# Kernel optimization log

Measured on AMD Instinct MI355X. Metric: run time of the kernel, lower is better.

The kernel has to match this reference:

```python
"""Two layers of a bidirectional hybrid diffusion / flow-matching backbone over latent tokens with a context prefix.

Per layer (sandwich RMSNorm around every sub-layer, adaLN shift/scale/gate from SiLU(c) or SiLU(c_ctx)):
  half-step SwiGLU FFN (residual weight 1/2)
  parallel head groups {Mamba-2 SSD | RG-LRU | HGRN2 | retention} reading the same normalised input,
    one combined input projection whose columns are partitioned among the groups,
    outputs concatenated over groups into one output projection
  half-step SwiGLU FFN (residual weight 1/2)
Context tokens pass through the same weights, are modulated by c_ctx and read only context tokens.
Every recurrent mixer runs a forward and a backward scan (separate decay / gate parameters where the
source model has learned ones); each latent scan starts from the final context state of its direction.

Inputs: x (BATCH, SEQ, D_MODEL), c (BATCH, D_MODEL), ctx (BATCH, CTX_LEN, D_MODEL), c_ctx (D_MODEL,),
per-layer weights stacked on a leading DEPTH axis.
Output: latent stream (BATCH, SEQ, D_MODEL).
"""
import math, functools
import jax, jax.numpy as jnp
from jax import lax

D_MODEL = 2048
BATCH = 4
SEQ = 2048
DEPTH = 2

GRID_W = 64
CTX_LEN = 256
N_MOD = 9
D_FF = 5632
CONV_W = 4
EPS = 1e-6
D_MIX = D_MODEL

SSD_WIDTH = D_MIX // 4
SSD_HEADDIM = 64
SSD_HEADS = SSD_WIDTH // SSD_HEADDIM
SSD_GROUPS = 2
SSD_STATE = 64
SSD_CHUNK = 128
SSD_XBC = SSD_WIDTH + 2 * SSD_GROUPS * SSD_STATE
LRU_WIDTH = D_MIX // 4
LRU_BLOCKS = 8
LRU_BLOCK_DIM = LRU_WIDTH // LRU_BLOCKS
LRU_C = 8.0
HGRN_WIDTH = D_MIX // 4
HGRN_HEADDIM = 128
HGRN_HEADS = HGRN_WIDTH // HGRN_HEADDIM
HGRN_CHUNK = 16
RET_WIDTH = D_MIX // 4
RET_V_DIM = 128
RET_HEADS = RET_WIDTH // RET_V_DIM
RET_QK_DIM = RET_V_DIM // 2
RET_CHUNK = 128
ROPE_BASE = 10000.0

SSD_COLS = SSD_WIDTH + SSD_XBC + 2 * SSD_HEADS
LRU_COLS = 2 * LRU_WIDTH
HGRN_COLS = 5 * HGRN_WIDTH
RET_COLS = 2 * RET_HEADS * RET_QK_DIM + 2 * RET_WIDTH
IN_COLS = SSD_COLS + LRU_COLS + HGRN_COLS + RET_COLS

F32 = jnp.float32


def rmsnorm(x, g=None):
    xf = x.astype(F32)
    y = xf * lax.rsqrt(jnp.mean(xf * xf, axis=-1, keepdims=True) + EPS)
    if g is not None:
        y = y * g.astype(F32)
    return y.astype(x.dtype)


def dwconv(x, w, b):
    '''Centred depthwise conv over time. x (B, T, C), w (CONV_W, C), b (C,); padding (1, 2).'''
    y = lax.conv_general_dilated(
        x, w.astype(x.dtype)[:, None, :], window_strides=(1,),
        padding=[((CONV_W - 1) // 2, CONV_W // 2)],
        dimension_numbers=('NWC', 'WIO', 'NWC'), feature_group_count=x.shape[-1])
    return y + b.astype(x.dtype)


def rope_1d(x, pos):
    half = x.shape[-1] // 2
    inv = ROPE_BASE ** (-jnp.arange(half, dtype=F32) / half)
    ang = pos.astype(F32)[:, None] * inv[None, :]
    cos, sin = jnp.cos(ang)[:, None, :], jnp.sin(ang)[:, None, :]
    x1, x2 = x[..., :half], x[..., half:]
    return jnp.concatenate([x1 * cos - x2 * sin, x1 * sin + x2 * cos], axis=-1)


def rope_2d(x, rows, cols):
    '''Axial rotary: first half of head dim rotated by grid row, second half by grid column.'''
    h = x.shape[-1] // 2
    return jnp.concatenate([rope_1d(x[..., :h], rows), rope_1d(x[..., h:], cols)], axis=-1)


def linear_scan(a, b, h0):
    '''h_t = a_t * h_{t-1} + b_t over axis 1; a, b (B, T, C), h0 (B, C).'''
    def comb(l, r):
        return (l[0] * r[0], r[0] * l[1] + r[1])
    a_cum, b_cum = lax.associative_scan(comb, (a, b), axis=1)
    h = a_cum * h0[:, None, :] + b_cum
    return h, h[:, -1]


def scalar_decay_chunks(q, k, v, log_a, s0, chunk):
    '''Chunkwise linear recurrence with per-head scalar decay.
    S_t = a_t S_{t-1} + k_t^T v_t, y_t = q_t S_t.
    q, k (B, T, H, N); v (B, T, H, P); log_a (B, T, H); s0 (B, H, N, P).'''
    Bn, T, H, N = q.shape
    P = v.shape[-1]
    nc = T // chunk
    qc = q.reshape(Bn, nc, chunk, H, N)
    kc = k.reshape(Bn, nc, chunk, H, N)
    vc = v.reshape(Bn, nc, chunk, H, P)
    cum = jnp.cumsum(log_a.astype(F32).reshape(Bn, nc, chunk, H), axis=2)
    tri = jnp.tril(jnp.ones((chunk, chunk), bool))[:, :, None]
    diff = cum[:, :, :, None, :] - cum[:, :, None, :, :]
    decay = jnp.where(tri, jnp.exp(jnp.where(tri, diff, 0.0)), 0.0)
    scores = jnp.einsum('bcthn,bcshn->bctsh', qc, kc) * decay
    y = jnp.einsum('bctsh,bcshp->bcthp', scores, vc)
    last = cum[:, :, -1]
    u = jnp.einsum('bcshn,bcshp->bchnp', kc * jnp.exp(last[:, :, None] - cum)[..., None], vc)

    def step(s, inp):
        g, uc = inp
        return g[..., None, None] * s + uc, s

    s_fin, s_in = lax.scan(step, s0, (jnp.moveaxis(jnp.exp(last), 1, 0), jnp.moveaxis(u, 1, 0)))
    y = y + jnp.einsum('bcthn,bchnp->bcthp', qc * jnp.exp(cum)[..., None], jnp.moveaxis(s_in, 0, 1))
    return y.reshape(Bn, T, H, P), s_fin


def vector_decay_chunks(q, k, v, log_f, s0, chunk):
    '''Chunkwise gated linear recurrence with per-key-channel decay.
    S_t = diag(f_t) S_{t-1} + k_t^T v_t, o_t = q_t S_t.
    q, k, log_f (B, T, H, K); v (B, T, H, V); s0 (B, H, K, V).'''
    Bn, T, H, K = q.shape
    V = v.shape[-1]
    nc = T // chunk
    qc = q.reshape(Bn, nc, chunk, H, K)
    kc = k.reshape(Bn, nc, chunk, H, K)
    vc = v.reshape(Bn, nc, chunk, H, V)
    cum = jnp.cumsum(log_f.astype(F32).reshape(Bn, nc, chunk, H, K), axis=2)
    tri = jnp.tril(jnp.ones((chunk, chunk), bool))[:, :, None, None]
    diff = cum[:, :, :, None] - cum[:, :, None, :]
    decay = jnp.where(tri, jnp.exp(jnp.where(tri, diff, 0.0)), 0.0)
    scores = jnp.einsum('bcthk,bcshk,bctshk->bctsh', qc, kc, decay)
    y = jnp.einsum('bctsh,bcshv->bcthv', scores, vc)
    last = cum[:, :, -1]
    u = jnp.einsum('bcshk,bcshv->bchkv', kc * jnp.exp(last[:, :, None] - cum), vc)

    def step(s, inp):
        g, uc = inp
        return g[..., None] * s + uc, s

    s_fin, s_in = lax.scan(step, s0, (jnp.moveaxis(jnp.exp(last), 1, 0), jnp.moveaxis(u, 1, 0)))
    y = y + jnp.einsum('bcthk,bchkv->bcthv', qc * jnp.exp(cum), jnp.moveaxis(s_in, 0, 1))
    return y.reshape(Bn, T, H, V), s_fin


def bidir_scan(scan, ctx_args, lat_args, s0, reverse):
    '''One direction: scan the context alone from s0, then the latent tokens from the final context state.'''
    if reverse:
        ctx_args = tuple(jnp.flip(t, axis=1) for t in ctx_args)
        lat_args = tuple(jnp.flip(t, axis=1) for t in lat_args)
    y_c, s_c = scan(*ctx_args, s0)
    y_l, _ = scan(*lat_args, s_c)
    if reverse:
        y_c, y_l = jnp.flip(y_c, axis=1), jnp.flip(y_l, axis=1)
    return y_c, y_l


def ssd_mixer(u_c, u_l, conv_w, conv_b, dt_bias, a_log, d_skip, norm_w):
    '''Mamba-2 SSD head group: centred conv on x/B/C, bidirectional chunked SSD, D skip, gated RMSNorm.'''
    def prep(u):
        Bn, T = u.shape[:2]
        z, xbc, dt = jnp.split(u, [SSD_WIDTH, SSD_WIDTH + SSD_XBC], axis=-1)
        xbc = jax.nn.silu(dwconv(xbc, conv_w, conv_b))
        xs, bm, cm = jnp.split(xbc, [SSD_WIDTH, SSD_WIDTH + SSD_GROUPS * SSD_STATE], axis=-1)
        rep = SSD_HEADS // SSD_GROUPS
        bm = jnp.repeat(bm.reshape(Bn, T, SSD_GROUPS, SSD_STATE), rep, axis=2)
        cm = jnp.repeat(cm.reshape(Bn, T, SSD_GROUPS, SSD_STATE), rep, axis=2)
        return z, xs.reshape(Bn, T, SSD_HEADS, SSD_HEADDIM), bm, cm, dt

    def dir_args(stream, d):
        _, xs, bm, cm, dt = stream
        delta = jax.nn.softplus(dt[..., d * SSD_HEADS:(d + 1) * SSD_HEADS] + dt_bias[d])
        return (cm, bm * delta[..., None], xs, -jnp.exp(a_log[d]) * delta)

    sc, sl = prep(u_c), prep(u_l)
    scan = functools.partial(scalar_decay_chunks, chunk=SSD_CHUNK)
    s0 = jnp.zeros((u_c.shape[0], SSD_HEADS, SSD_STATE, SSD_HEADDIM), F32)
    y_c = sc[1] * d_skip[:, None]
    y_l = sl[1] * d_skip[:, None]
    for d in range(2):
        yc_d, yl_d = bidir_scan(scan, dir_args(sc, d), dir_args(sl, d), s0, d == 1)
        y_c = y_c + yc_d
        y_l = y_l + yl_d

    def out(y, z):
        return rmsnorm(y.reshape(z.shape) * jax.nn.silu(z), norm_w)

    return out(y_c, sc[0]), out(y_l, sl[0])


def rglru_mixer(u_c, u_l, conv_w, conv_b, wa, ba, wx, bx, lam):
    '''Griffin recurrent head group: centred conv, bidirectional RG-LRU, GeLU gate branch.'''
    def prep(u):
        xb, gb = jnp.split(u, 2, axis=-1)
        return dwconv(xb, conv_w, conv_b), gb

    def dir_args(xb, d):
        Bn, T = xb.shape[:2]
        xr = xb.reshape(Bn, T, LRU_BLOCKS, LRU_BLOCK_DIM)
        r = jax.nn.sigmoid(jnp.einsum('bthi,hij->bthj', xr, wa[d]) + ba[d])
        i = jax.nn.sigmoid(jnp.einsum('bthi,hij->bthj', xr, wx[d]) + bx[d])
        log_a = -LRU_C * r * jax.nn.softplus(-lam[d]).reshape(LRU_BLOCKS, LRU_BLOCK_DIM)
        b = jnp.sqrt(jnp.maximum(-jnp.expm1(2.0 * log_a), 1e-12)) * (i * xr)
        return (jnp.exp(log_a).reshape(Bn, T, LRU_WIDTH), b.reshape(Bn, T, LRU_WIDTH))

    (xc, gc), (xl, gl) = prep(u_c), prep(u_l)
    h0 = jnp.zeros((u_c.shape[0], LRU_WIDTH), F32)
    h_c = jnp.zeros_like(xc)
    h_l = jnp.zeros_like(xl)
    for d in range(2):
        hc_d, hl_d = bidir_scan(linear_scan, dir_args(xc, d), dir_args(xl, d), h0, d == 1)
        h_c = h_c + hc_d
        h_l = h_l + hl_d
    return h_c * jax.nn.gelu(gc), h_l * jax.nn.gelu(gl)


def hgrn2_mixer(u_c, u_l, lb, norm_w):
    '''HGRN2 head group: forget gate with layer lower bound, key = 1 - f, bidirectional chunkwise scan,
    per-head RMSNorm and swish output gate. lb (2, HGRN_WIDTH) per direction.'''
    def prep(u):
        Bn, T = u.shape[:2]
        hs = lambda t: t.reshape(Bn, T, HGRN_HEADS, HGRN_HEADDIM)
        q, ff, fb, i, g = jnp.split(u, 5, axis=-1)
        return hs(jax.nn.silu(q) * HGRN_HEADDIM ** -0.5), (hs(ff), hs(fb)), hs(i), g

    def dir_args(stream, d):
        q, fr, i, _ = stream
        lbd = lb[d].reshape(HGRN_HEADS, HGRN_HEADDIM)
        f = lbd + (1.0 - lbd) * jax.nn.sigmoid(fr[d])
        return (q, 1.0 - f, i, jnp.log(f))

    sc, sl = prep(u_c), prep(u_l)
    scan = functools.partial(vector_decay_chunks, chunk=HGRN_CHUNK)
    s0 = jnp.zeros((u_c.shape[0], HGRN_HEADS, HGRN_HEADDIM, HGRN_HEADDIM), F32)
    o_c = jnp.zeros_like(sc[2])
    o_l = jnp.zeros_like(sl[2])
    for d in range(2):
        oc_d, ol_d = bidir_scan(scan, dir_args(sc, d), dir_args(sl, d), s0, d == 1)
        o_c = o_c + oc_d
        o_l = o_l + ol_d

    def out(o, g):
        return rmsnorm(o, norm_w).reshape(g.shape) * jax.nn.silu(g)

    return out(o_c, sc[3]), out(o_l, sl[3])


def retention_mixer(u_c, u_l, rows, cols, log_decay):
    '''RetNet retention head group: 2D rotary on latent q/k (context at position zero), multi-scale
    fixed decays, bidirectional chunkwise-recurrent form, per-head norm, swish gate.'''
    qk = RET_HEADS * RET_QK_DIM

    def prep(u, rotate):
        Bn, T = u.shape[:2]
        q, k, v, g = jnp.split(u, [qk, 2 * qk, 2 * qk + RET_WIDTH], axis=-1)
        q = q.reshape(Bn, T, RET_HEADS, RET_QK_DIM)
        k = k.reshape(Bn, T, RET_HEADS, RET_QK_DIM)
        if rotate:
            q, k = rope_2d(q, rows, cols), rope_2d(k, rows, cols)
        la = jnp.broadcast_to(log_decay, (Bn, T, RET_HEADS))
        return (q, k * RET_QK_DIM ** -0.5, v.reshape(Bn, T, RET_HEADS, RET_V_DIM), la), g

    (ac, gc), (al, gl) = prep(u_c, False), prep(u_l, True)
    scan = functools.partial(scalar_decay_chunks, chunk=RET_CHUNK)
    s0 = jnp.zeros((u_c.shape[0], RET_HEADS, RET_QK_DIM, RET_V_DIM), F32)
    o_c = jnp.zeros_like(ac[2])
    o_l = jnp.zeros_like(al[2])
    for d in range(2):
        oc_d, ol_d = bidir_scan(scan, ac, al, s0, d == 1)
        o_c = o_c + oc_d
        o_l = o_l + ol_d

    def out(o, g):
        return jax.nn.silu(g) * rmsnorm(o).reshape(g.shape)

    return out(o_c, gc), out(o_l, gl)


def swiglu_half_step(x, m, j, g_pre, g_post, w1, w3, w2):
    '''Sandwich-normed, adaLN-modulated SwiGLU FFN added with residual weight 1/2.'''
    h = rmsnorm(x, g_pre) * (1.0 + m[:, j + 1]) + m[:, j]
    y = (jax.nn.silu(h @ w1) * (h @ w3)) @ w2
    return x + 0.5 * m[:, j + 2] * rmsnorm(y, g_post)


def setup_inputs(seed: int = 0) -> dict:
    key = jax.random.key(seed)
    ks = iter(jax.random.split(key, 40))

    def nrm(shape, s):
        return jax.random.normal(next(ks), shape, F32) * s

    dt = jnp.exp(jax.random.uniform(next(ks), (DEPTH, 2, SSD_HEADS), F32,
                                    minval=math.log(1e-3), maxval=math.log(1e-1)))
    a_c = jax.random.uniform(next(ks), (DEPTH, 2, LRU_WIDTH), F32, minval=0.9, maxval=0.999)
    a_lru = a_c ** (1.0 / LRU_C)
    return {
        'x': nrm((BATCH, SEQ, D_MODEL), 1.0),
        'c': nrm((BATCH, D_MODEL), 1.0),
        'ctx': nrm((BATCH, CTX_LEN, D_MODEL), 1.0),
        'c_ctx': nrm((D_MODEL,), 1.0),
        'w_mod': nrm((DEPTH, D_MODEL, N_MOD * D_MODEL), 0.5 * D_MODEL ** -0.5),
        'b_mod': nrm((DEPTH, N_MOD * D_MODEL), 0.02),
        'norm_pre': 1.0 + nrm((DEPTH, 3, D_MODEL), 0.02),
        'norm_post': 1.0 + nrm((DEPTH, 3, D_MODEL), 0.02),
        'ffn_w1': nrm((DEPTH, 2, D_MODEL, D_FF), D_MODEL ** -0.5),
        'ffn_w3': nrm((DEPTH, 2, D_MODEL, D_FF), D_MODEL ** -0.5),
        'ffn_w2': nrm((DEPTH, 2, D_FF, D_MODEL), D_FF ** -0.5),
        'w_in': nrm((DEPTH, D_MODEL, IN_COLS), D_MODEL ** -0.5),
        'w_out': nrm((DEPTH, D_MIX, D_MODEL), D_MIX ** -0.5),
        'ssd_conv_w': nrm((DEPTH, CONV_W, SSD_XBC), CONV_W ** -0.5),
        'ssd_conv_b': nrm((DEPTH, SSD_XBC), 0.02),
        'ssd_dt_bias': dt + jnp.log(-jnp.expm1(-dt)),
        'ssd_a_log': jnp.log(jax.random.uniform(next(ks), (DEPTH, 2, SSD_HEADS), F32, minval=1.0, maxval=16.0)),
        'ssd_d': 1.0 + nrm((DEPTH, SSD_HEADS), 0.1),
        'ssd_norm_w': 1.0 + nrm((DEPTH, SSD_WIDTH), 0.02),
        'lru_conv_w': nrm((DEPTH, CONV_W, LRU_WIDTH), CONV_W ** -0.5),
        'lru_conv_b': nrm((DEPTH, LRU_WIDTH), 0.02),
        'lru_wa': nrm((DEPTH, 2, LRU_BLOCKS, LRU_BLOCK_DIM, LRU_BLOCK_DIM), LRU_BLOCK_DIM ** -0.5),
        'lru_ba': nrm((DEPTH, 2, LRU_BLOCKS, LRU_BLOCK_DIM), 0.02),
        'lru_wx': nrm((DEPTH, 2, LRU_BLOCKS, LRU_BLOCK_DIM, LRU_BLOCK_DIM), LRU_BLOCK_DIM ** -0.5),
        'lru_bx': nrm((DEPTH, 2, LRU_BLOCKS, LRU_BLOCK_DIM), 0.02),
        'lru_lambda': jnp.log(a_lru) - jnp.log1p(-a_lru),
        'hgrn_lb_logits': nrm((2, DEPTH, HGRN_WIDTH), 1.0),
        'hgrn_norm_w': 1.0 + nrm((DEPTH, HGRN_HEADDIM), 0.02),
    }


def reference(x, c, ctx, c_ctx, w_mod, b_mod, norm_pre, norm_post, ffn_w1, ffn_w3, ffn_w2,
              w_in, w_out, ssd_conv_w, ssd_conv_b, ssd_dt_bias, ssd_a_log, ssd_d, ssd_norm_w,
              lru_conv_w, lru_conv_b, lru_wa, lru_ba, lru_wx, lru_bx, lru_lambda,
              hgrn_lb_logits, hgrn_norm_w):
    Bn, L, D = x.shape
    ROWS = L // GRID_W
    rr, cc = jnp.meshgrid(jnp.arange(ROWS), jnp.arange(GRID_W), indexing='ij')
    rows, cols = rr.reshape(-1), cc.reshape(-1)
    sm = jax.nn.softmax(hgrn_lb_logits.astype(F32), axis=1)
    lb_all = jnp.cumsum(sm, axis=1) - sm[:, :1]
    ret_log_decay = jnp.log1p(-jnp.exp2(-5.0 - jnp.arange(RET_HEADS, dtype=F32)))
    splits = [SSD_COLS, SSD_COLS + LRU_COLS, SSD_COLS + LRU_COLS + HGRN_COLS]

    xl, xc = x, ctx
    for l in range(DEPTH):
        last = l == DEPTH - 1
        m_l = (jax.nn.silu(c) @ w_mod[l] + b_mod[l]).reshape(Bn, N_MOD, 1, D)
        m_c = (jax.nn.silu(c_ctx) @ w_mod[l] + b_mod[l]).reshape(1, N_MOD, 1, D)

        xl = swiglu_half_step(xl, m_l, 0, norm_pre[l, 0], norm_post[l, 0], ffn_w1[l, 0], ffn_w3[l, 0], ffn_w2[l, 0])
        xc = swiglu_half_step(xc, m_c, 0, norm_pre[l, 0], norm_post[l, 0], ffn_w1[l, 0], ffn_w3[l, 0], ffn_w2[l, 0])

        h_l = rmsnorm(xl, norm_pre[l, 1]) * (1.0 + m_l[:, 4]) + m_l[:, 3]
        h_c = rmsnorm(xc, norm_pre[l, 1]) * (1.0 + m_c[:, 4]) + m_c[:, 3]
        ua_l, ub_l, uc_l, ud_l = jnp.split((h_l @ w_in[l]).astype(F32), splits, axis=-1)
        ua_c, ub_c, uc_c, ud_c = jnp.split((h_c @ w_in[l]).astype(F32), splits, axis=-1)
        ya = ssd_mixer(ua_c, ua_l, ssd_conv_w[l], ssd_conv_b[l], ssd_dt_bias[l], ssd_a_log[l], ssd_d[l], ssd_norm_w[l])
        yb = rglru_mixer(ub_c, ub_l, lru_conv_w[l], lru_conv_b[l], lru_wa[l], lru_ba[l], lru_wx[l], lru_bx[l], lru_lambda[l])
        yc = hgrn2_mixer(uc_c, uc_l, lb_all[:, l], hgrn_norm_w[l])
        yd = retention_mixer(ud_c, ud_l, rows, cols, ret_log_decay)
        y_l = jnp.concatenate([ya[1], yb[1], yc[1], yd[1]], axis=-1).astype(xl.dtype) @ w_out[l]
        xl = xl + m_l[:, 5] * rmsnorm(y_l, norm_post[l, 1])
        if not last:
            y_c = jnp.concatenate([ya[0], yb[0], yc[0], yd[0]], axis=-1).astype(xc.dtype) @ w_out[l]
            xc = xc + m_c[:, 5] * rmsnorm(y_c, norm_post[l, 1])

        xl = swiglu_half_step(xl, m_l, 6, norm_pre[l, 2], norm_post[l, 2], ffn_w1[l, 1], ffn_w3[l, 1], ffn_w2[l, 1])
        if not last:
            xc = swiglu_half_step(xc, m_c, 6, norm_pre[l, 2], norm_post[l, 2], ffn_w1[l, 1], ffn_w3[l, 1], ffn_w2[l, 1])
    return xl
```

## Files before the change

### kernel.hip

```cpp
#include <hip/hip_runtime.h>
#include <hip/hip_cooperative_groups.h>
#include <cstdio>
#include <cstdint>
namespace cg = cooperative_groups;
#ifndef MK_SINGLE
#define MK_SINGLE 1
#endif
namespace pg8 {
#define PG8_LAS __attribute__((address_space(3)))
typedef unsigned short bf16_t;
typedef short bf16x8 __attribute__((ext_vector_type(8)));
typedef float f32x4 __attribute__((ext_vector_type(4)));
typedef unsigned u32x4 __attribute__((ext_vector_type(4)));
constexpr int BM = 256, BK = 64, HALF = 128, HTB = HALF * BK * 2  , STAGE_BYTES = 8 * HTB, NXCD = 8, WGM = 8;

__host__ __device__ __forceinline__ int lds_byte(int r, int c) { const int st = (r >> 4) * 2 + (c >> 5), rr = r & 15, cc = c & 31, ob = rr * 64 + cc * 2; return st * 1024 + (ob ^ (((ob >> 9) & 1) << 5)); }
__host__ __device__ __forceinline__ void stage_rc(int b, int& R, int& C) { const int st = b / 1024, sb = b % 1024, swz = sb ^ (((sb >> 9) & 1) << 5); R = (st >> 1) * 16 + swz / 64; C = (st & 1) * 32 + (swz % 64) / 2; }
__host__ __device__ __forceinline__ int perm32(int rho) { const int n = rho >> 4, i = rho & 15; return 8 * (i >> 2) + 4 * n + (i & 3); }

struct Unit { int pm, pn; };
struct Gemm { const bf16_t* A; const bf16_t* Bt; int M, N, K, ld; };

struct StaticOrder {
    int nM, nN, nwg, G, c;
    __host__ __device__ void init(int M, int N, int G_, int c_) { nM = M / BM; nN = N / BM; nwg = nM * nN; G = G_; c = c_; }
    __host__ __device__ bool next(int i, Unit& u) const {
        const long L = (long)i * G + c; if (L >= nwg) return false;
        int wgid = (int)L; { const int q = nwg / NXCD, r = nwg % NXCD, xcd = wgid % NXCD, off = wgid / NXCD; wgid = (xcd < r ? xcd * (q + 1) : r * (q + 1) + (xcd - r) * q) + off; }
        const int nig = WGM * nN, gid = wgid / nig, fm = gid * WGM, gsz = (nM - fm) < WGM ? (nM - fm) : WGM;
        u.pm = fm + ((wgid % nig) % gsz); u.pn = (wgid % nig) / gsz; return true;
    }
    __device__ __forceinline__ void a_ready(const Unit&) const {}
    __device__ __forceinline__ void done(const Unit&) const {}
};

__device__ __forceinline__ unsigned cvt_pk_bf16(float lo, float hi) { unsigned r; asm volatile("v_cvt_pk_bf16_f32 %0, %1, %2" : "=v"(r) : "v"(lo), "v"(hi)); return r; }
template <class Epi, class Sched, bool ALIGN_EPI = false, bool SP2 = false>
__device__ __forceinline__ void gemm_phase(PG8_LAS unsigned char* lds, const Gemm g, const Sched& S, const Epi& E) {
    int tid_l = threadIdx.x; asm volatile("" : "+v"(tid_l)); const int tid = tid_l, wid = __builtin_amdgcn_readfirstlane(tid >> 6), lane = tid & 63, wr = wid >> 2, wc = wid & 3, fr = lane & 15, fq = lane >> 4;
    const int K = g.ld, nt = g.K / BK;
    unsigned voffA[2], voffB[2];
#pragma unroll
    for (int i = 0; i < 2; ++i) { int R, C; stage_rc(tid * 16 + i * 8192, R, C); const int Rb = Epi::PERM ? ((R & ~31) + perm32(R & 31)) : R;
        voffA[i] = (unsigned)(R * K + C) * 2u; voffB[i] = (unsigned)(Rb * K + C) * 2u; }
    const size_t kstep = (size_t)(BK * 2);
    const size_t hstep = (size_t)HALF * K * 2;
    const size_t tstep = 2 * hstep;
    const unsigned ldsw = (unsigned)wid * 1024u;
    const int aoff = lds_byte(wr * 64 + fr, fq * 8), boff = lds_byte(wc * 32 + fr, fq * 8);
#define PG8_SA(b, h) (((b) * 2 + (h)) * HTB)
#define PG8_SB(b, h) ((4 + (b) * 2 + (h)) * HTB)
#define PG8_STAGE(bufoff, gbase, voff) do { _Pragma("unroll") for (int _i = 0; _i < 2; ++_i) \
        __builtin_amdgcn_global_load_lds((const unsigned*)((const char*)(gbase) + (voff)[_i]), (PG8_LAS unsigned*)(lds + (bufoff) + ldsw + _i * 8192), 16, 0, 0); } while (0)
#define PG8_LDA(dst, b, h) do { _Pragma("unroll") for (int m = 0; m < 4; ++m) _Pragma("unroll") for (int k = 0; k < 2; ++k) dst[m][k] = *(const PG8_LAS bf16x8*)(lds + PG8_SA(b, h) + aoff + m * 2048 + k * 1024); } while (0)
#define PG8_LDB(dst, b, h) do { _Pragma("unroll") for (int n = 0; n < 2; ++n) _Pragma("unroll") for (int k = 0; k < 2; ++k) dst[n][k] = *(const PG8_LAS bf16x8*)(lds + PG8_SB(b, h) + boff + n * 2048 + k * 1024); } while (0)
#define PG8_MMA(ai, bj, At, Bt) do { __builtin_amdgcn_s_setprio(1); _Pragma("unroll") for (int m = 0; m < 4; ++m) _Pragma("unroll") for (int n = 0; n < 2; ++n) _Pragma("unroll") for (int k = 0; k < 2; ++k) \
        acc[ai][bj][m][n] = __builtin_amdgcn_mfma_f32_16x16x32_bf16(Bt[n][k], At[m][k], acc[ai][bj][m][n], 0, 0, 0); __builtin_amdgcn_s_setprio(0); } while (0)
#define PG8_WAIT_V(n) asm volatile("s_waitcnt vmcnt(" #n ")" ::: "memory")
#define PG8_WAIT_L(n) asm volatile("s_waitcnt lgkmcnt(" #n ")" ::: "memory")
#define PG8_BAR __builtin_amdgcn_s_barrier()
#define PG8_SCHED __builtin_amdgcn_sched_barrier(0)
    Unit cur, nxt; int ui = 0;
    if (!S.next(0, cur)) return;
    f32x4 acc[2][2][4][2];
#pragma unroll
    for (int a = 0; a < 2; ++a)
#pragma unroll
        for (int b = 0; b < 2; ++b)
#pragma unroll
            for (int m = 0; m < 4; ++m)
#pragma unroll
                for (int n = 0; n < 2; ++n) acc[a][b][m][n] = (f32x4){0.f, 0.f, 0.f, 0.f};
    bf16x8 At[4][2], B0[2][2], B1[2][2];
    const char* cA = (const char*)g.A + (size_t)cur.pm * tstep; const char* cB = (const char*)g.Bt + (size_t)cur.pn * tstep;
    S.a_ready(cur);
    if constexpr (SP2) {
        PG8_STAGE(PG8_SB(0, 0), cB, voffB); PG8_STAGE(PG8_SB(0, 1), cB + hstep, voffB); PG8_STAGE(PG8_SA(0, 0), cA, voffA); PG8_STAGE(PG8_SA(0, 1), cA + hstep, voffA);
        if (wr == 1) PG8_BAR;
        PG8_WAIT_V(2); PG8_BAR;
        PG8_STAGE(PG8_SB(1, 0), cB + kstep, voffB); PG8_STAGE(PG8_SA(1, 0), cA + kstep, voffA); PG8_STAGE(PG8_SB(1, 1), cB + hstep + kstep, voffB);
        PG8_WAIT_V(6); PG8_BAR;
    } else {
        PG8_STAGE(PG8_SB(0, 0), cB, voffB); PG8_STAGE(PG8_SA(0, 0), cA, voffA); PG8_STAGE(PG8_SB(0, 1), cB + hstep, voffB); PG8_STAGE(PG8_SA(0, 1), cA + hstep, voffA);
        if (wr == 1) PG8_BAR;
        PG8_WAIT_V(4); PG8_BAR;
        PG8_STAGE(PG8_SB(1, 0), cB + kstep, voffB); PG8_STAGE(PG8_SA(1, 0), cA + kstep, voffA); PG8_STAGE(PG8_SB(1, 1), cB + hstep + kstep, voffB);
        PG8_WAIT_V(6); PG8_BAR;
    }
    for (;;) {
        const bool has_next = S.next(ui + 1, nxt);
        const char* nA = has_next ? (const char*)g.A + (size_t)nxt.pm * tstep : cA; const char* nB = has_next ? (const char*)g.Bt + (size_t)nxt.pn * tstep : cB;
        for (int t = 0; t < nt; t += 2) {
            const bool last = (t == nt - 2);
            const char* a1 = cA + (size_t)(t + 1) * kstep;
            const char* a2 = last ? nA : cA + (size_t)(t + 2) * kstep; const char* b2 = last ? nB : cB + (size_t)(t + 2) * kstep;
            const char* a3 = a2 + kstep; const char* b3 = b2 + kstep;
            if (last && has_next) S.a_ready(nxt);
            if constexpr (SP2) {
            PG8_LDB(B0, 0, 0); PG8_LDB(B1, 0, 1); PG8_SCHED; PG8_LDA(At, 0, 0); PG8_STAGE(PG8_SA(1, 1), a1 + hstep, voffA);
            PG8_WAIT_V(8); PG8_WAIT_L(0); PG8_BAR; PG8_MMA(0, 0, At, B0); PG8_MMA(0, 1, At, B1); PG8_BAR; PG8_SCHED;
            PG8_LDA(At, 0, 1); PG8_STAGE(PG8_SB(0, 0), b2, voffB); PG8_STAGE(PG8_SB(0, 1), b2 + hstep, voffB); PG8_STAGE(PG8_SA(0, 0), a2, voffA);
            PG8_WAIT_V(8); PG8_WAIT_L(0); PG8_BAR; PG8_MMA(1, 0, At, B0); PG8_MMA(1, 1, At, B1); PG8_BAR; PG8_SCHED;
            PG8_LDB(B0, 1, 0); PG8_LDB(B1, 1, 1); PG8_SCHED; PG8_LDA(At, 1, 0); PG8_STAGE(PG8_SA(0, 1), a2 + hstep, voffA);
            PG8_WAIT_V(8); PG8_WAIT_L(0); PG8_BAR; PG8_MMA(0, 0, At, B0); PG8_MMA(0, 1, At, B1); PG8_BAR; PG8_SCHED;
            PG8_LDA(At, 1, 1); PG8_STAGE(PG8_SB(1, 0), b3, voffB); PG8_STAGE(PG8_SB(1, 1), b3 + hstep, voffB); PG8_STAGE(PG8_SA(1, 0), a3, voffA);
            PG8_WAIT_V(8); PG8_WAIT_L(0); PG8_BAR; PG8_MMA(1, 0, At, B0); PG8_MMA(1, 1, At, B1); PG8_BAR; PG8_SCHED;
            } else {
            PG8_LDB(B0, 0, 0); PG8_SCHED; PG8_LDA(At, 0, 0); PG8_STAGE(PG8_SA(1, 1), a1 + hstep, voffA);
            PG8_WAIT_L(8); PG8_BAR; PG8_WAIT_L(0); PG8_MMA(0, 0, At, B0); PG8_BAR; PG8_SCHED;
            PG8_LDB(B1, 0, 1); PG8_STAGE(PG8_SB(0, 0), b2, voffB);
            PG8_BAR; PG8_WAIT_L(0); PG8_MMA(0, 1, At, B1); PG8_BAR;
            PG8_LDA(At, 0, 1); PG8_STAGE(PG8_SA(0, 0), a2, voffA);
            PG8_BAR; PG8_WAIT_L(0); PG8_MMA(1, 0, At, B0); PG8_BAR; PG8_SCHED;
            PG8_STAGE(PG8_SB(0, 1), b2 + hstep, voffB);
            PG8_WAIT_V(6); PG8_BAR; PG8_MMA(1, 1, At, B1); PG8_BAR;
            PG8_LDB(B0, 1, 0); PG8_SCHED; PG8_LDA(At, 1, 0); PG8_STAGE(PG8_SA(0, 1), a2 + hstep, voffA);
            PG8_WAIT_L(8); PG8_BAR; PG8_WAIT_L(0); PG8_MMA(0, 0, At, B0); PG8_BAR; PG8_SCHED;
            PG8_LDB(B1, 1, 1); PG8_STAGE(PG8_SB(1, 0), b3, voffB);
            PG8_BAR; PG8_WAIT_L(0); PG8_MMA(0, 1, At, B1); PG8_BAR;
            PG8_LDA(At, 1, 1); PG8_STAGE(PG8_SA(1, 0), a3, voffA);
            PG8_BAR; PG8_WAIT_L(0); PG8_MMA(1, 0, At, B0); PG8_BAR; PG8_SCHED;
            PG8_STAGE(PG8_SB(1, 1), b3 + hstep, voffB);
            PG8_WAIT_V(6); PG8_BAR; PG8_MMA(1, 1, At, B1); PG8_BAR;
            }
        }
        if constexpr (ALIGN_EPI) { if (wr == 0) PG8_BAR; }
        if constexpr (!Epi::AFTER_DRAIN) { E(acc, cur, wr, wc, fr, fq); S.done(cur); }
        if (!has_next) break;
#pragma unroll
        for (int a = 0; a < 2; ++a)
#pragma unroll
            for (int b = 0; b < 2; ++b)
#pragma unroll
                for (int m = 0; m < 4; ++m)
#pragma unroll
                    for (int n = 0; n < 2; ++n) acc[a][b][m][n] = (f32x4){0.f, 0.f, 0.f, 0.f};
        cur = nxt; cA = nA; cB = nB; ++ui;
        if constexpr (ALIGN_EPI) { if (wr == 1) PG8_BAR; }
    }
    PG8_WAIT_V(0);
    if constexpr (!ALIGN_EPI) { if (wr == 0) PG8_BAR; }
    PG8_BAR;
    if constexpr (Epi::AFTER_DRAIN) { E.fused(acc, cur, wr, wc, fr, fq, lds, wid, lane); S.done(cur); }
#undef PG8_SA
#undef PG8_SB
#undef PG8_STAGE
#undef PG8_LDA
#undef PG8_LDB
#undef PG8_MMA
#undef PG8_WAIT_V
#undef PG8_WAIT_L
#undef PG8_BAR
#undef PG8_SCHED
}
}

#define LAS __attribute__((address_space(3)))
typedef unsigned short bf16;
typedef float f32x4 __attribute__((ext_vector_type(4)));
typedef float f32x2 __attribute__((ext_vector_type(2)));
typedef unsigned u32x4 __attribute__((ext_vector_type(4)));
typedef unsigned u32x2 __attribute__((ext_vector_type(2)));
typedef short bf16x8_t __attribute__((ext_vector_type(8)));
constexpr int DM = 2048, NB = 4, TL = 2048, TC = 256, MLAT = NB * TL, MCTX = NB * TC, MALL = MLAT + MCTX;
constexpr int FF = 5632, NUP = 2 * FF, NIN = 6416, NINP = 6656, NMODV = 9 * DM;
constexpr int TSTEPS = TL + TC, NTILES = TSTEPS / 32;
constexpr float EPS = 1e-6f;
constexpr int U_SSD_XBC = 512, U_SSD_DT = 1280, U_LRU_X = 1296, U_LRU_G = 1808;
constexpr int U_HG_Q = 2320, U_HG_F = 2832, U_HG_I = 3856, U_HG_G = 4368;
constexpr int U_RT_Q = 4880, U_RT_K = 5136, U_RT_V = 5392, U_RT_G = 5904;
constexpr int NPHASES = 26;
constexpr int LDS_BYTES = 147456;
constexpr size_t MiB = 1u << 20;
constexpr size_t WS_MOD = 1 * MiB, WS_W13 = 2 * MiB, WS_W2 = 178 * MiB, WS_WIN = 266 * MiB, WS_WOUT = 318 * MiB, WS_X = 334 * MiB, WS_H = 406 * MiB,
                 WS_Y = 442 * MiB, WS_U = 514 * MiB, WS_XBC = 748 * MiB, WS_LA = 775 * MiB, WS_LB = 811 * MiB, WS_YD = 847 * MiB, WS_END = 991 * MiB;

struct Params {
    const float *x, *c, *ctx, *c_ctx, *w_mod, *b_mod, *norm_pre, *norm_post, *ffn_w1, *ffn_w3, *ffn_w2, *w_in, *w_out,
        *ssd_conv_w, *ssd_conv_b, *ssd_dt_bias, *ssd_a_log, *ssd_d, *ssd_norm_w, *lru_conv_w, *lru_conv_b, *lru_wa, *lru_ba, *lru_wx, *lru_bx, *lru_lambda,
        *hgrn_lb_logits, *hgrn_norm_w;
    float* out; unsigned char* ws; int ph_lo, ph_hi;
};

__device__ __forceinline__ float sigmoid_(float x) { return __builtin_amdgcn_rcpf(1.f + __expf(-x)); }
__device__ __forceinline__ float silu_(float x) { return x * sigmoid_(x); }
__device__ __forceinline__ float softplus_(float x) { return fmaxf(x, 0.f) + log1pf(__expf(-fabsf(x))); }
__device__ __forceinline__ float gelu_tanh_(float x) { const float z = 0.7978845608f * (x + 0.044715f * x * x * x); const float t = 1.f - 2.f * __builtin_amdgcn_rcpf(1.f + __expf(2.f * z)); return 0.5f * x * (1.f + t); }
__device__ __forceinline__ unsigned f2bf(float f) { unsigned u = __builtin_bit_cast(unsigned, f); return (u + 0x7fffu + ((u >> 16) & 1u)) >> 16; }
__device__ __forceinline__ unsigned pk2(float lo, float hi) { return f2bf(lo) | (f2bf(hi) << 16); }
__device__ __forceinline__ float wave_sum(float v) {
#pragma unroll
    for (int o = 1; o < 64; o <<= 1) v += __shfl_xor(v, o);
    return v;
}
__device__ __forceinline__ float half_sum(float v) {
#pragma unroll
    for (int o = 1; o < 32; o <<= 1) v += __shfl_xor(v, o);
    return v;
}
__device__ __forceinline__ float dot4(f32x4 a) { return (a.x * a.x + a.y * a.y) + (a.z * a.z + a.w * a.w); }
__device__ __forceinline__ f32x4 ld_bf4(const bf16* p) { const u32x2 w = *(const u32x2*)p; return (f32x4){__builtin_bit_cast(float, w.x << 16), __builtin_bit_cast(float, w.x & 0xffff0000u), __builtin_bit_cast(float, w.y << 16), __builtin_bit_cast(float, w.y & 0xffff0000u)}; }
#define LDS_WAIT() asm volatile("s_waitcnt lgkmcnt(0)" ::: "memory")
__device__ __forceinline__ int tid_() { int t = threadIdx.x; asm volatile("" : "+v"(t)); return t; }
__device__ __forceinline__ int bid_() { int t = blockIdx.x; asm volatile("" : "+s"(t)); return t; }
__device__ __forceinline__ int scan_row(int b, int d, int i) {
    if (i < TC) { const int t = d ? (TC - 1 - i) : i; return MLAT + b * TC + t; }
    int t = i - TC; if (d) t = TL - 1 - t; return b * TL + t;
}

#define XB_TMO      128
#define XB_XCNT(j)  (256  + 64 * (j))
#define XB_XSUB(j)  (1280 + 64 * (j))
#define XB_XGEN(j)  (2304 + 64 * (j))
#define XB_TOP      3328
#define XB_TOPGEN   3392
#define XCD_BAR_WORDS 3456
#define XB_SPIN_CAP (1u << 18)

__device__ __forceinline__ unsigned xb_ld(unsigned* p)              { return __hip_atomic_load(p, __ATOMIC_RELAXED, __HIP_MEMORY_SCOPE_AGENT); }
__device__ __forceinline__ unsigned xb_add(unsigned* p, unsigned v) { return __hip_atomic_fetch_add(p, v, __ATOMIC_RELAXED, __HIP_MEMORY_SCOPE_AGENT); }
__device__ __forceinline__ unsigned xb_xcc_id() { return (unsigned)__builtin_amdgcn_s_getreg((3 << 11) | 20) & 0xFu; }
#define XB_SPIN(cond, bar) do { unsigned _sp = 0; while (cond) { __builtin_amdgcn_s_sleep(1); \
    if ((++_sp & 255u) == 0u) { if (xb_ld(&(bar)[XB_TMO])) break; if (_sp > XB_SPIN_CAP) { atomicAdd(&(bar)[XB_TMO], 1u); break; } } } } while (0)

struct XcdBarrier {
    unsigned* bar; unsigned x;
    volatile LAS unsigned* st;
};

__device__ __forceinline__ XcdBarrier xcd_barrier_post(unsigned* bar, volatile LAS unsigned* st) {
    XcdBarrier b; b.bar = bar; b.x = xb_xcc_id(); b.st = st;
    if (threadIdx.x == 0) (void)xb_add(&bar[XB_XCNT(b.x)], 1u);
    return b;
}
__device__ __forceinline__ void xcd_barrier_complete(unsigned* bar, unsigned x, unsigned& nloc, unsigned& nx) {
    const unsigned G = gridDim.x * gridDim.y * gridDim.z;
    unsigned sum, cnt, mine, sp = 0u;
    for (;;) {
        sum = 0u; cnt = 0u; mine = 0u;
#pragma unroll
        for (unsigned j = 0; j < 16; ++j) { const unsigned c = xb_ld(&bar[XB_XCNT(j)]); sum += c; cnt += (c > 0u) ? 1u : 0u; mine = (j == x) ? c : mine; }
        if (sum == G) break;
        __builtin_amdgcn_s_sleep(1);
        if ((++sp & 255u) == 0u) { if (xb_ld(&bar[XB_TMO])) break; if (sp > XB_SPIN_CAP) { atomicAdd(&bar[XB_TMO], 1u); break; } }
    }
    nloc = mine > 0u ? mine : 1u; nx = cnt > 0u ? cnt : 1u;
}

__device__ __forceinline__ void xcd_barrier(const XcdBarrier& b) {
    asm volatile("s_waitcnt vmcnt(0)" ::: "memory");
    __syncthreads();
    if (threadIdx.x == 0) {
        unsigned* bar = b.bar;
        __builtin_amdgcn_s_waitcnt(0);
        unsigned nloc = b.st[0], nx = b.st[1];
        if (nloc == 0u) { xcd_barrier_complete(bar, b.x, nloc, nx); b.st[0] = nloc; b.st[1] = nx; }
        const unsigned old = xb_add(&bar[XB_XSUB(b.x)], 1u);
        const unsigned gen = old / nloc;
        if (old + 1u == (gen + 1u) * nloc) {
            __builtin_amdgcn_fence(__ATOMIC_RELEASE, "agent");
            asm volatile("s_waitcnt vmcnt(0)" ::: "memory");
            const unsigned og = xb_add(&bar[XB_TOP], 1u);
            const unsigned tg = og / nx;
            if (og + 1u == (tg + 1u) * nx) xb_add(&bar[XB_TOPGEN], 1u);
            else XB_SPIN(xb_ld(&bar[XB_TOPGEN]) == tg, bar);
            __builtin_amdgcn_fence(__ATOMIC_ACQUIRE, "agent");
            xb_add(&bar[XB_XGEN(b.x)], 1u);
            asm volatile("s_waitcnt vmcnt(0)" ::: "memory");
        } else {
            XB_SPIN(xb_ld(&bar[XB_XGEN(b.x)]) == gen, bar);
            __builtin_amdgcn_fence(__ATOMIC_ACQUIRE, "agent");
            asm volatile("s_waitcnt vmcnt(0)" ::: "memory");
        }
    }
    __syncthreads();
}

namespace pg8 {
struct EpiSwiGLU {
    static constexpr bool PERM = true, AFTER_DRAIN = false;
    bf16_t* O; int ldc;
    __device__ __forceinline__ void operator()(const f32x4 (&acc)[2][2][4][2], const Unit& u, int wr, int wc, int fr, int fq) const {
        const int row0 = u.pm * BM + wr * 64 + fr, col0 = u.pn * HALF + wc * 32 + 8 * fq;
#pragma unroll
        for (int ai = 0; ai < 2; ++ai)
#pragma unroll
            for (int m = 0; m < 4; ++m) {
                bf16_t* rowp = O + (size_t)(row0 + ai * HALF + m * 16) * ldc + col0;
                const f32x4 a0 = acc[ai][0][m][0], a1 = acc[ai][0][m][1], b0 = acc[ai][1][m][0], b1 = acc[ai][1][m][1];
                float r[8];
#pragma unroll
                for (int j = 0; j < 4; ++j) { r[j] = a0[j] * __builtin_amdgcn_rcpf(1.f + __expf(-a0[j])) * b0[j]; r[4 + j] = a1[j] * __builtin_amdgcn_rcpf(1.f + __expf(-a1[j])) * b1[j]; }
                u32x4 w; w.x = cvt_pk_bf16(r[0], r[1]); w.y = cvt_pk_bf16(r[2], r[3]); w.z = cvt_pk_bf16(r[4], r[5]); w.w = cvt_pk_bf16(r[6], r[7]);
                *(u32x4*)rowp = w;
                asm volatile("" ::: "memory");
            }
    }
};
struct EpiF32 {
    static constexpr bool PERM = false, AFTER_DRAIN = false;
    float* O; int ldc; int asbf;
    __device__ __forceinline__ void operator()(const f32x4 (&acc)[2][2][4][2], const Unit& u, int wr, int wc, int fr, int fq) const {
        const int row0 = u.pm * BM + wr * 64 + fr, col0 = u.pn * BM + wc * 32 + 4 * fq;
        if (asbf) {
            bf16_t* Ob = (bf16_t*)O;
#pragma unroll
            for (int ai = 0; ai < 2; ++ai)
#pragma unroll
                for (int m = 0; m < 4; ++m) {
                    bf16_t* rowp = Ob + (size_t)(row0 + ai * HALF + m * 16) * ldc + col0;
#pragma unroll
                    for (int bj = 0; bj < 2; ++bj)
#pragma unroll
                        for (int n = 0; n < 2; ++n) { const f32x4 v = acc[ai][bj][m][n]; u32x2 w; w.x = cvt_pk_bf16(v[0], v[1]); w.y = cvt_pk_bf16(v[2], v[3]); *(u32x2*)(rowp + bj * HALF + n * 16) = w; }
                }
            return;
        }
#pragma unroll
        for (int ai = 0; ai < 2; ++ai)
#pragma unroll
            for (int m = 0; m < 4; ++m) {
                float* rowp = O + (size_t)(row0 + ai * HALF + m * 16) * ldc + col0;
#pragma unroll
                for (int bj = 0; bj < 2; ++bj)
#pragma unroll
                    for (int n = 0; n < 2; ++n) *(f32x4*)(rowp + bj * HALF + n * 16) = acc[ai][bj][m][n];
            }
    }
};
}


namespace pg8 {
struct Order2 {
    StaticOrder so; int one, valid; Unit u1;
    __device__ bool next(int i, Unit& u) const { if (one) { if (i > 0 || !valid) return false; u = u1; return true; } return so.next(i, u); }
    __device__ __forceinline__ void a_ready(const Unit&) const {}
    __device__ __forceinline__ void done(const Unit&) const {}
};
}
__device__ __forceinline__ void transpose_item64(const float* __restrict__ W, int K, int N, bf16* __restrict__ WT, int mode, float* scr, int item, int lane) {
    const int nblk = (N + 63) >> 6, kb = item / nblk, nb = item - kb * nblk, k0 = kb << 6, n0 = nb << 6;
    const int lr = lane >> 4, lc = (lane & 15) << 2;
    const bool ok = (n0 + lc) < N;
#pragma unroll
    for (int i = 0; i < 16; ++i) {
        const int kk = 4 * i + lr; f32x4 v = {0.f, 0.f, 0.f, 0.f};
        if (ok) v = __builtin_nontemporal_load((const f32x4*)(W + (size_t)(k0 + kk) * N + n0 + lc));
        float* s = scr + kk * 65 + lc; s[0] = v.x; s[1] = v.y; s[2] = v.z; s[3] = v.w;
    }
    LDS_WAIT();
    const int c = lane & 7;
#pragma unroll
    for (int j = 0; j < 8; ++j) {
        const int n = (lane >> 3) + 8 * j; const float* s = scr + (8 * c) * 65 + n;
        u32x4 o; o.x = pk2(s[0], s[65]); o.y = pk2(s[2 * 65], s[3 * 65]); o.z = pk2(s[4 * 65], s[5 * 65]); o.w = pk2(s[6 * 65], s[7 * 65]);
        const int dn = n0 + n; int row = dn; if (mode) row = ((dn >> 7) << 8) + (dn & 127) + (mode == 2 ? 128 : 0);
        *(u32x4*)(WT + (size_t)row * K + k0 + 8 * c) = o;
    }
    LDS_WAIT();
}

__device__ __forceinline__ void prologue_phase(const Params& P, float* L) {
    const int tid = tid_(), lane = tid & 63, wave = __builtin_amdgcn_readfirstlane(tid >> 6);
    unsigned char* ws = P.ws;
    float* MOD = (float*)(ws + WS_MOD);
    float* sc = L;
    float* red = L + 5 * DM;
    for (int i = tid; i < 5 * DM; i += 512) { const int r = i >> 11, k = i & (DM - 1); const float v = r < 4 ? P.c[r * DM + k] : P.c_ctx[k]; sc[i] = silu_(v); }
    __syncthreads();
    for (int it = bid_(); it < 1152; it += gridDim.x) {
        const int l = it / 576, j0 = (it % 576) * 32;
        const float* Wm = P.w_mod + (size_t)l * DM * NMODV;
        const int kr = lane >> 3, c4 = (lane & 7) << 2;
        f32x4 acc[5];
#pragma unroll
        for (int r = 0; r < 5; ++r) acc[r] = (f32x4){0.f, 0.f, 0.f, 0.f};
        const int kbase = wave * 256 + kr;
#pragma unroll 16
        for (int kk = 0; kk < 256; kk += 8) {
            const int k = kbase + kk; const f32x4 w = __builtin_nontemporal_load((const f32x4*)(Wm + (size_t)k * NMODV + j0 + c4));
#pragma unroll
            for (int r = 0; r < 5; ++r) acc[r] += w * sc[r * DM + k];
        }
#pragma unroll
        for (int r = 0; r < 5; ++r)
#pragma unroll
            for (int e = 0; e < 4; ++e) { float v = acc[r][e]; v += __shfl_xor(v, 8); v += __shfl_xor(v, 16); v += __shfl_xor(v, 32); acc[r][e] = v; }
        if (lane < 8) {
#pragma unroll
            for (int r = 0; r < 5; ++r) *(f32x4*)&red[(wave * 5 + r) * 32 + c4] = acc[r];
        }
        __syncthreads();
        if (tid < 160) { const int r = tid >> 5, j = tid & 31; float s_ = 0.f;
#pragma unroll
            for (int w = 0; w < 8; ++w) s_ += red[(w * 5 + r) * 32 + j];
            MOD[(size_t)(l * 5 + r) * NMODV + j0 + j] = s_ + P.b_mod[l * NMODV + j0 + j]; }
        __syncthreads();
    }
    bf16* W13 = (bf16*)(ws + WS_W13); bf16* W2 = (bf16*)(ws + WS_W2); bf16* WIN = (bf16*)(ws + WS_WIN); bf16* WOUT = (bf16*)(ws + WS_WOUT);
    float* scr = L + wave * (64 * 65);
    const int gw = bid_() * 8 + wave, NGW = gridDim.x * 8;
    constexpr int I_F = 2816, I_LF = 3 * I_F, I_FFN = 4 * I_LF, I_IN = 32 * 101, I_OUT = 32 * 32, I_ALL = I_FFN + 2 * I_IN + 2 * I_OUT;
    for (int it = gw; it < I_ALL; it += NGW) {
        int r = it;
        if (r < I_FFN) {
            const int lf = r / I_LF, q = r % I_LF, which = q / I_F, item = q % I_F;
            if (which == 0) transpose_item64(P.ffn_w1 + (size_t)lf * DM * FF, DM, FF, W13 + (size_t)lf * NUP * DM, 1, scr, item, lane);
            else if (which == 1) transpose_item64(P.ffn_w3 + (size_t)lf * DM * FF, DM, FF, W13 + (size_t)lf * NUP * DM, 2, scr, item, lane);
            else transpose_item64(P.ffn_w2 + (size_t)lf * FF * DM, FF, DM, W2 + (size_t)lf * DM * FF, 0, scr, item, lane);
        } else {
            r -= I_FFN;
            if (r < 2 * I_IN) { const int l = r / I_IN, item = r % I_IN; transpose_item64(P.w_in + (size_t)l * DM * NIN, DM, NIN, WIN + (size_t)l * NINP * DM, 0, scr, item, lane); }
            else { r -= 2 * I_IN; const int l = r / I_OUT, item = r % I_OUT; transpose_item64(P.w_out + (size_t)l * DM * DM, DM, DM, WOUT + (size_t)l * DM * DM, 0, scr, item, lane); }
        }
    }
}

__device__ __forceinline__ void rowwise_phase(const Params& P, int mrows, bool first, int l_post, int j_post, int gate_idx, float coef, bool final_, int l_pre, int j_pre, int shift_idx, int scale_idx) {
    const int tid = tid_(), lane = tid & 63, wave = __builtin_amdgcn_readfirstlane(tid >> 6);
    const int gw = bid_() * 8 + wave, NGW = gridDim.x * 8;
    const float* MOD = (const float*)(P.ws + WS_MOD);
    float* X = (float*)(P.ws + WS_X); const float* Y = (const float*)(P.ws + WS_Y); bf16* H = (bf16*)(P.ws + WS_H);
    for (int row = gw; row < mrows; row += NGW) {
        const int b = row < MLAT ? (row >> 11) : 4;
        f32x4 xv[8]; float ss_new = 0.f;
        if (first) {
            const float* src = row < MLAT ? P.x + (size_t)row * DM : P.ctx + (size_t)(row - MLAT) * DM;
#pragma unroll
            for (int j = 0; j < 8; ++j) xv[j] = *(const f32x4*)(src + 4 * lane + 256 * j);
        } else {
            const float* xr = (l_post == 0 && j_post == 0) ? (row < MLAT ? P.x + (size_t)row * DM : P.ctx + (size_t)(row - MLAT) * DM) : X + (size_t)row * DM;
            f32x4 yv[8]; float ss = 0.f;
            if (row < MLAT) {
                const bf16* yb = (const bf16*)Y + (size_t)row * DM;
#pragma unroll
                for (int j = 0; j < 8; ++j) { const u32x2 w = *(const u32x2*)(yb + 4 * lane + 256 * j);
                    yv[j] = (f32x4){__builtin_bit_cast(float, w.x << 16), __builtin_bit_cast(float, w.x & 0xffff0000u), __builtin_bit_cast(float, w.y << 16), __builtin_bit_cast(float, w.y & 0xffff0000u)}; }
            } else {
                const bf16* pr = (const bf16*)(P.ws + WS_YD) + (size_t)(row - MLAT) * DM;
#pragma unroll
                for (int j = 0; j < 8; ++j) yv[j] = ld_bf4(pr + 4 * lane + 256 * j);
                for (int ks = 1; ks < 8; ++ks) {
#pragma unroll
                    for (int j = 0; j < 8; ++j) yv[j] += ld_bf4(pr + (size_t)ks * MCTX * DM + 4 * lane + 256 * j);
                }
            }
            const float* gp = P.norm_post + (size_t)(l_post * 3 + j_post) * DM; const float* mg = MOD + (size_t)(l_post * 5 + b) * NMODV + gate_idx * DM;
            float sxx = 0.f, sxt = 0.f, stt = 0.f;
#pragma unroll
            for (int j = 0; j < 8; ++j) { const int c = 4 * lane + 256 * j; xv[j] = *(const f32x4*)(xr + c); const f32x4 g4 = *(const f32x4*)(gp + c), m4 = *(const f32x4*)(mg + c);
                ss += dot4(yv[j]); yv[j] = yv[j] * g4 * m4; sxx += dot4(xv[j]); stt += dot4(yv[j]);
                const f32x4 xt = xv[j] * yv[j]; sxt += (xt.x + xt.y) + (xt.z + xt.w); }
#pragma unroll
            for (int o = 1; o < 64; o <<= 1) { ss += __shfl_xor(ss, o); sxx += __shfl_xor(sxx, o); sxt += __shfl_xor(sxt, o); stt += __shfl_xor(stt, o); }
            const float rs = rsqrtf(ss * (1.f / DM) + EPS) * coef;
            ss_new = sxx + 2.f * rs * sxt + rs * rs * stt;
#pragma unroll
            for (int j = 0; j < 8; ++j) xv[j] += yv[j] * rs;
        }
        if (final_) {
            float* o = P.out + (size_t)row * DM;
#pragma unroll
            for (int j = 0; j < 8; ++j) *(f32x4*)(o + 4 * lane + 256 * j) = xv[j];
            continue;
        }
        {
            float* xr = X + (size_t)row * DM; float ss = 0.f;
#pragma unroll
            for (int j = 0; j < 8; ++j) { if (!first) *(f32x4*)(xr + 4 * lane + 256 * j) = xv[j]; else ss += dot4(xv[j]); }
            if (first) ss = wave_sum(ss); else ss = ss_new;
            const float rs = rsqrtf(ss * (1.f / DM) + EPS);
            const float* gp = P.norm_pre + (size_t)(l_pre * 3 + j_pre) * DM; const float* mb = MOD + (size_t)(l_pre * 5 + b) * NMODV;
            bf16* hr = H + (size_t)row * DM;
#pragma unroll
            for (int j = 0; j < 8; ++j) { const int c = 4 * lane + 256 * j; const f32x4 g4 = *(const f32x4*)(gp + c), sh = *(const f32x4*)(mb + shift_idx * DM + c), scl = *(const f32x4*)(mb + scale_idx * DM + c);
                const f32x4 h = (xv[j] * rs) * g4 * (scl + 1.f) + sh; u32x2 w; w.x = pk2(h.x, h.y); w.y = pk2(h.z, h.w); *(u32x2*)(hr + c) = w; }
        }
    }
}

__device__ __forceinline__ f32x4 conv4(const float* __restrict__ U, int row, int col, const float* __restrict__ cw, int C, const float* __restrict__ cb) {
    int t, len; if (row < MLAT) { t = row & (TL - 1); len = TL; } else { t = (row - MLAT) & (TC - 1); len = TC; }
    f32x4 acc = *(const f32x4*)cb;
#pragma unroll
    for (int j = 0; j < 4; ++j) { const int tt = t + j - 1; if (tt >= 0 && tt < len) { const f32x4 xx = *(const f32x4*)(U + (size_t)(row + j - 1) * NINP + col); const f32x4 w = *(const f32x4*)(cw + j * C); acc += xx * w; } }
    return acc;
}
__device__ __forceinline__ void prep_phase(const Params& P, float* L, int l) {
    const int tid = tid_();
    const float* U = (const float*)(P.ws + WS_U); bf16* XBC = (bf16*)(P.ws + WS_XBC); float* LA = (float*)(P.ws + WS_LA); bf16* LB = (bf16*)(P.ws + WS_LB);
    { const float* cw = P.ssd_conv_w + (size_t)l * 4 * 768; const float* cb = P.ssd_conv_b + (size_t)l * 768;
      for (int idx = bid_() * 512 + tid; idx < (MALL / 16) * 192; idx += gridDim.x * 512) {
          const int chunk = idx / 192, c4 = (idx - chunk * 192) << 2, row0 = chunk * 16;
          int t0, len; if (row0 < MLAT) { t0 = row0 & (TL - 1); len = TL; } else { t0 = (row0 - MLAT) & (TC - 1); len = TC; }
          const f32x4 w0 = *(const f32x4*)(cw + c4), w1 = *(const f32x4*)(cw + 768 + c4), w2 = *(const f32x4*)(cw + 2 * 768 + c4), w3 = *(const f32x4*)(cw + 3 * 768 + c4), bb = *(const f32x4*)(cb + c4);
          const float* up = U + (size_t)row0 * NINP + U_SSD_XBC + c4;
          const f32x4 z4 = {0.f, 0.f, 0.f, 0.f};
          f32x4 xm1 = (t0 > 0) ? *(const f32x4*)(up - NINP) : z4, x0 = *(const f32x4*)up, x1 = *(const f32x4*)(up + NINP);
#pragma unroll
          for (int r = 0; r < 16; ++r) {
              const f32x4 x2 = (t0 + r + 2 < len) ? *(const f32x4*)(up + (size_t)(r + 2) * NINP) : z4;
              f32x4 v = bb + xm1 * w0 + x0 * w1 + x1 * w2 + x2 * w3;
              v.x = silu_(v.x); v.y = silu_(v.y); v.z = silu_(v.z); v.w = silu_(v.w);
              { u32x2 w_; w_.x = pk2(v.x, v.y); w_.y = pk2(v.z, v.w); *(u32x2*)(XBC + (size_t)(row0 + r) * 768 + c4) = w_; }
              xm1 = x0; x0 = x1; x1 = x2;
          } } }
    unsigned short* WT = (unsigned short*)L;
    unsigned short* xb = WT + 4 * 64 * 72;
    float* xs = (float*)(xb + 64 * 72);
    const float* cw = P.lru_conv_w + (size_t)l * 4 * 512; const float* cb = P.lru_conv_b + (size_t)l * 512;
    const int lane = tid & 63, wave = __builtin_amdgcn_readfirstlane(tid >> 6), fr = lane & 15, fq = lane >> 4;
    int cur_h = -1;
    for (int it = bid_(); it < 144 * 8; it += gridDim.x) {
        const int h = it & 7, row0 = (it >> 3) * 64;
        __syncthreads();
        if (h != cur_h) {
            for (int i = tid; i < 4 * 4096; i += 512) { const int m = i >> 12, ii = (i >> 6) & 63, j = i & 63, d = m >> 1; const float* src = (m & 1) ? P.lru_wx : P.lru_wa;
                WT[(m * 64 + j) * 72 + ii] = (unsigned short)f2bf(src[((size_t)(l * 2 + d) * 8 + h) * 4096 + ii * 64 + j]); }
            cur_h = h;
        }
        for (int i = tid; i < 1024; i += 512) { const int r = i >> 4, c4 = (i & 15) << 2;
            const f32x4 v = conv4(U, row0 + r, U_LRU_X + h * 64 + c4, cw + h * 64 + c4, 512, cb + h * 64 + c4);
            *(f32x4*)&xs[r * 68 + c4] = v; u32x2 w; w.x = pk2(v.x, v.y); w.y = pk2(v.z, v.w); *(u32x2*)&xb[r * 72 + c4] = w; }
        __syncthreads();
        {
            const int tt = wave & 3, d = wave >> 2;
            f32x4 acc[2][4];
#pragma unroll
            for (int g2 = 0; g2 < 2; ++g2)
#pragma unroll
                for (int jt = 0; jt < 4; ++jt) acc[g2][jt] = (f32x4){0.f, 0.f, 0.f, 0.f};
#pragma unroll
            for (int ks = 0; ks < 2; ++ks) {
                const bf16x8_t a = *(const bf16x8_t*)&xb[(tt * 16 + fr) * 72 + ks * 32 + fq * 8];
#pragma unroll
                for (int g2 = 0; g2 < 2; ++g2)
#pragma unroll
                    for (int jt = 0; jt < 4; ++jt) { const bf16x8_t bq = *(const bf16x8_t*)&WT[((d * 2 + g2) * 64 + jt * 16 + fr) * 72 + ks * 32 + fq * 8];
                        acc[g2][jt] = __builtin_amdgcn_mfma_f32_16x16x32_bf16(a, bq, acc[g2][jt], 0, 0, 0); }
            }
#pragma unroll
            for (int jt = 0; jt < 4; ++jt) {
                const int j = jt * 16 + fr, c = h * 64 + j;
                const float ba1 = P.lru_ba[(size_t)(l * 2 + d) * 512 + c], bx1 = P.lru_bx[(size_t)(l * 2 + d) * 512 + c], sp = softplus_(-P.lru_lambda[(size_t)(l * 2 + d) * 512 + c]);
#pragma unroll
                for (int jj = 0; jj < 4; ++jj) {
                    const int t = tt * 16 + 4 * fq + jj, row = row0 + t;
                    const float rg = sigmoid_(acc[0][jt][jj] + ba1), ig = sigmoid_(acc[1][jt][jj] + bx1);
                    const float la = -8.f * rg * sp;
                    const float a_ = __expf(la); LA[((size_t)d * MALL + row) * 512 + c] = a_;
                    LB[((size_t)d * MALL + row) * 512 + c] = (bf16)f2bf(sqrtf(fmaxf(1.f - a_ * a_, 1e-12f)) * (ig * xs[t * 68 + j]));
                }
            }
        }
    }
}


#define MEMFENCE() asm volatile("" ::: "memory")
struct StepOps { f32x4 k0, k1, q0, q1; float v, a; };
__device__ __forceinline__ void ssd_core(const float* __restrict__ qs, const float* __restrict__ ks, const float* __restrict__ vs, const float* __restrict__ as, const float* __restrict__ la, const float* __restrict__ lb,
                                         float* __restrict__ lo, float* __restrict__ yp, f32x2& S0, f32x2& S1, f32x2& S2, f32x2& S3, float& hl, int tid, int p, int sl, float dsk, bool has_a) {
    StepOps c, n;
#define LD_OPS(o, s_) do { (o).k0 = *(const f32x4*)&ks[(s_) * 64 + sl * 8]; (o).k1 = *(const f32x4*)&ks[(s_) * 64 + sl * 8 + 4]; (o).q0 = *(const f32x4*)&qs[(s_) * 64 + sl * 8]; (o).q1 = *(const f32x4*)&qs[(s_) * 64 + sl * 8 + 4]; \
        (o).v = vs[(s_) * 64 + p]; (o).a = has_a ? as[(s_)] : dsk; } while (0)
#define DO_STEP(o, s_) do { const float a_ = has_a ? (o).a : dsk; const float v_ = (o).v; \
        S0 = S0 * a_ + (f32x2){(o).k0.x, (o).k0.y} * v_; S1 = S1 * a_ + (f32x2){(o).k0.z, (o).k0.w} * v_; S2 = S2 * a_ + (f32x2){(o).k1.x, (o).k1.y} * v_; S3 = S3 * a_ + (f32x2){(o).k1.z, (o).k1.w} * v_; \
        const f32x2 y2_ = ((f32x2){(o).q0.x, (o).q0.y} * S0 + (f32x2){(o).q0.z, (o).q0.w} * S1) + ((f32x2){(o).q1.x, (o).q1.y} * S2 + (f32x2){(o).q1.z, (o).q1.w} * S3); \
        float y_ = y2_.x + y2_.y; if (has_a && sl == 0) y_ += dsk * v_; yp[(s_) * 512 + tid] = y_; } while (0)
    LD_OPS(c, 0); MEMFENCE();
#pragma unroll 2
    for (int s = 0; s < 32; s += 2) {
        LD_OPS(n, s + 1); MEMFENCE();
        DO_STEP(c, s); MEMFENCE();
        if (s + 2 < 32) { LD_OPS(c, s + 2); } MEMFENCE();
        DO_STEP(n, s + 1); MEMFENCE();
    }
#undef LD_OPS
#undef DO_STEP
    if (has_a && tid < 64) {
#pragma unroll 8
        for (int s = 0; s < 32; ++s) { hl = la[s * 64 + tid] * hl + lb[s * 64 + tid]; lo[s * 64 + tid] = hl; }
    }
}
__device__ __forceinline__ void hgrn_core(const float* __restrict__ qs, const float* __restrict__ fs, const float* __restrict__ vs, float* __restrict__ yp, f32x2& S0, f32x2& S1, f32x2& S2, f32x2& S3, int tid, int p, int sl) {
    StepOps c, n;
#define LD_OPS(o, s_) do { (o).k0 = *(const f32x4*)&fs[(s_) * 128 + sl * 4]; (o).k1 = *(const f32x4*)&fs[(s_) * 128 + 64 + sl * 4]; (o).q0 = *(const f32x4*)&qs[(s_) * 128 + sl * 4]; (o).q1 = *(const f32x4*)&qs[(s_) * 128 + 64 + sl * 4]; \
        (o).v = vs[(s_) * 32 + p]; } while (0)
#define DO_STEP(o, s_) do { const f32x2 v2_ = {(o).v, (o).v}; \
        S0 = v2_ + (f32x2){(o).k0.x, (o).k0.y} * (S0 - v2_); S1 = v2_ + (f32x2){(o).k0.z, (o).k0.w} * (S1 - v2_); S2 = v2_ + (f32x2){(o).k1.x, (o).k1.y} * (S2 - v2_); S3 = v2_ + (f32x2){(o).k1.z, (o).k1.w} * (S3 - v2_); \
        const f32x2 y2_ = ((f32x2){(o).q0.x, (o).q0.y} * S0 + (f32x2){(o).q0.z, (o).q0.w} * S1) + ((f32x2){(o).q1.x, (o).q1.y} * S2 + (f32x2){(o).q1.z, (o).q1.w} * S3); \
        yp[(s_) * 512 + tid] = y2_.x + y2_.y; } while (0)
    LD_OPS(c, 0); MEMFENCE();
#pragma unroll 2
    for (int s = 0; s < 32; s += 2) {
        LD_OPS(n, s + 1); MEMFENCE();
        DO_STEP(c, s); MEMFENCE();
        if (s + 2 < 32) { LD_OPS(c, s + 2); } MEMFENCE();
        DO_STEP(n, s + 1); MEMFENCE();
    }
#undef LD_OPS
#undef DO_STEP
}
constexpr int L_YP = 12544;
__device__ __forceinline__ void scan_ssd(const Params& P, float* L, int l, int c) {
    const int tid = tid_(), b = c >> 4, d = (c >> 3) & 1, h = c & 7, g = h >> 2;
    const float* U = (const float*)(P.ws + WS_U); const float* XBC = (const float*)(P.ws + WS_XBC); const float* LA = (const float*)(P.ws + WS_LA); const float* LB = (const float*)(P.ws + WS_LB);
    bf16* YD = (bf16*)(P.ws + WS_YD);
    float* qs = L; float* ks = L + 2048; float* vs = L + 4096; float* as = L + 6144; float* la = L + 6400; float* lb = L + 8448; float* lo = L + 10496; float* yp = L + L_YP;
    const float dtb = P.ssd_dt_bias[(l * 2 + d) * 8 + h], aneg = -__expf(P.ssd_a_log[(l * 2 + d) * 8 + h]), dsk = (d == 0) ? P.ssd_d[l * 8 + h] : 0.f;
    const int st = tid >> 4, sc4 = (tid & 15) << 2, p = tid >> 3, sl = tid & 7;
    f32x2 S0 = {0.f, 0.f}, S1 = {0.f, 0.f}, S2 = {0.f, 0.f}, S3 = {0.f, 0.f}; float hl = 0.f;
    f32x4 rx, rB, rC, ra, rb; float rdt;
#define SSD_LOAD(tile) do { const int row_ = scan_row(b, d, (tile) * 32 + st); const float* xr_ = XBC + (size_t)row_ * 768; \
        rx = *(const f32x4*)(xr_ + h * 64 + sc4); rB = *(const f32x4*)(xr_ + 512 + g * 64 + sc4); rC = *(const f32x4*)(xr_ + 640 + g * 64 + sc4); \
        rdt = U[(size_t)row_ * NINP + U_SSD_DT + d * 8 + h]; \
        ra = *(const f32x4*)(LA + ((size_t)d * MALL + row_) * 512 + h * 64 + sc4); rb = *(const f32x4*)(LB + ((size_t)d * MALL + row_) * 512 + h * 64 + sc4); } while (0)
    __syncthreads();
    SSD_LOAD(0);
    for (int tile = 0; tile < NTILES; ++tile) {
        { const float delta = softplus_(rdt + dtb);
          *(f32x4*)&vs[st * 64 + sc4] = rx; *(f32x4*)&ks[st * 64 + sc4] = rB * delta; *(f32x4*)&qs[st * 64 + sc4] = rC;
          if ((tid & 15) == 0) as[st] = __expf(aneg * delta);
          *(f32x4*)&la[st * 64 + sc4] = ra; *(f32x4*)&lb[st * 64 + sc4] = rb; }
        __syncthreads();
        if (tile + 1 < NTILES) SSD_LOAD(tile + 1);
        ssd_core(qs, ks, vs, as, la, lb, lo, yp, S0, S1, S2, S3, hl, tid, p, sl, dsk, true);
        __syncthreads();
#pragma unroll
        for (int j = 0; j < 4; ++j) {
            const int idx = tid + 512 * j, t = idx >> 6, pp = idx & 63;
            const f32x4 a0 = *(const f32x4*)&yp[t * 512 + pp * 8], a1 = *(const f32x4*)&yp[t * 512 + pp * 8 + 4];
            const int row = scan_row(b, d, tile * 32 + t);
            YD[((size_t)(0 * 2 + d) * MALL + row) * 512 + h * 64 + pp] = ((a0.x + a0.y) + (a0.z + a0.w)) + ((a1.x + a1.y) + (a1.z + a1.w));
            YD[((size_t)(1 * 2 + d) * MALL + row) * 512 + h * 64 + pp] = lo[t * 64 + pp];
        }
    }
#undef SSD_LOAD
}
__device__ __forceinline__ void scan_ret(const Params& P, float* L, int c) {
    const int tid = tid_(), b = c >> 4, h = (c >> 2) & 3, d = (c >> 1) & 1, vh = c & 1;
    const float* U = (const float*)(P.ws + WS_U); bf16* YD = (bf16*)(P.ws + WS_YD);
    float* qs = L; float* ks = L + 2048; float* vs = L + 4096; float* rope = L + 6400; float* yp = L + L_YP;
    const float a = 1.f - exp2f(-5.f - (float)h);
    const int st = tid >> 4, rem = tid & 15, sc4 = rem << 2, isk = rem >> 3, hs = (rem >> 2) & 1, cc = rem & 3, p = tid >> 3, sl = tid & 7;
    __syncthreads();
    for (int i = tid; i < 1024; i += 512) { const int pos = i >> 4, fi = i & 15; const float inv = exp2f(-(float)fi * 0.83048202372184f); const float rev = ((float)pos * inv) * 0.15915494309189535f;
        rope[2 * i] = __builtin_amdgcn_cosf(rev); rope[2 * i + 1] = __builtin_amdgcn_sinf(rev); }
    f32x2 S0 = {0.f, 0.f}, S1 = {0.f, 0.f}, S2 = {0.f, 0.f}, S3 = {0.f, 0.f};
    f32x4 r1, r2, rv;
    const int qkbase = (isk ? U_RT_K : U_RT_Q) + h * 64 + hs * 32 + 4 * cc;
#define RET_LOAD(tile) do { const float* ur_ = U + (size_t)scan_row(b, d, (tile) * 32 + st) * NINP; r1 = *(const f32x4*)(ur_ + qkbase); r2 = *(const f32x4*)(ur_ + qkbase + 16); \
        rv = *(const f32x4*)(ur_ + U_RT_V + h * 128 + vh * 64 + sc4); } while (0)
    RET_LOAD(0);
    for (int tile = 0; tile < NTILES; ++tile) {
        { f32x4 o1 = r1, o2 = r2;
          if (tile >= TC / 32) {
              const int tok = scan_row(b, d, tile * 32 + st) & (TL - 1); const int pos = hs ? (tok & 63) : (tok >> 6);
              const f32x4 cs0 = *(const f32x4*)&rope[(pos * 16 + 4 * cc) * 2], cs1 = *(const f32x4*)&rope[(pos * 16 + 4 * cc) * 2 + 4];
              const f32x4 cv = {cs0.x, cs0.z, cs1.x, cs1.z}, sv = {cs0.y, cs0.w, cs1.y, cs1.w};
              o1 = r1 * cv - r2 * sv; o2 = r1 * sv + r2 * cv;
          }
          float* dst = isk ? ks : qs; const float scl = isk ? 0.125f : 1.f;
          *(f32x4*)&dst[st * 64 + hs * 32 + 4 * cc] = o1 * scl; *(f32x4*)&dst[st * 64 + hs * 32 + 16 + 4 * cc] = o2 * scl;
          *(f32x4*)&vs[st * 64 + sc4] = rv; }
        __syncthreads();
        if (tile + 1 < NTILES) RET_LOAD(tile + 1);
        { float hl_ = 0.f; ssd_core(qs, ks, vs, vs, vs, vs, yp, yp, S0, S1, S2, S3, hl_, tid, p, sl, a, false); }
        __syncthreads();
#pragma unroll
        for (int j = 0; j < 4; ++j) {
            const int idx = tid + 512 * j, t = idx >> 6, pp = idx & 63;
            const f32x4 a0 = *(const f32x4*)&yp[t * 512 + pp * 8], a1 = *(const f32x4*)&yp[t * 512 + pp * 8 + 4];
            const int row = scan_row(b, d, tile * 32 + t);
            YD[((size_t)(3 * 2 + d) * MALL + row) * 512 + h * 128 + vh * 64 + pp] = ((a0.x + a0.y) + (a0.z + a0.w)) + ((a1.x + a1.y) + (a1.z + a1.w));
        }
    }
#undef RET_LOAD
}
__device__ __forceinline__ void scan_hgrn(const Params& P, float* L, int l, int c) {
    const int tid = tid_(), b = c >> 5, h = (c >> 3) & 3, d = (c >> 2) & 1, vq = c & 3;
    const float* U = (const float*)(P.ws + WS_U); bf16* YD = (bf16*)(P.ws + WS_YD);
    float* qs = L; float* fs = L + 4096; float* vs = L + 8192; float* yp = L + L_YP;
    const int st = tid >> 5, sc4 = (tid & 31) << 2, p = tid >> 4, sl = tid & 15;
    f32x4 lbv = {0.f, 0.f, 0.f, 0.f};
    if (l == 1) { const f32x4 g0 = *(const f32x4*)(P.hgrn_lb_logits + (size_t)(d * 2 + 0) * 512 + h * 128 + sc4), g1 = *(const f32x4*)(P.hgrn_lb_logits + (size_t)(d * 2 + 1) * 512 + h * 128 + sc4);
        lbv.x = sigmoid_(g1.x - g0.x); lbv.y = sigmoid_(g1.y - g0.y); lbv.z = sigmoid_(g1.z - g0.z); lbv.w = sigmoid_(g1.w - g0.w); }
    f32x2 S0 = {0.f, 0.f}, S1 = {0.f, 0.f}, S2 = {0.f, 0.f}, S3 = {0.f, 0.f};
    f32x4 rq0, rq1, rf0, rf1, rv = {0.f, 0.f, 0.f, 0.f};
#define HG_LOAD(tile) do { const float* u0_ = U + (size_t)scan_row(b, d, (tile) * 32 + st) * NINP; const float* u1_ = U + (size_t)scan_row(b, d, (tile) * 32 + st + 16) * NINP; \
        rq0 = *(const f32x4*)(u0_ + U_HG_Q + h * 128 + sc4); rq1 = *(const f32x4*)(u1_ + U_HG_Q + h * 128 + sc4); \
        rf0 = *(const f32x4*)(u0_ + U_HG_F + d * 512 + h * 128 + sc4); rf1 = *(const f32x4*)(u1_ + U_HG_F + d * 512 + h * 128 + sc4); \
        if (tid < 256) rv = *(const f32x4*)(U + (size_t)scan_row(b, d, (tile) * 32 + (tid >> 3)) * NINP + U_HG_I + h * 128 + vq * 32 + ((tid & 7) << 2)); } while (0)
    __syncthreads();
    HG_LOAD(0);
    for (int tile = 0; tile < NTILES; ++tile) {
        { f32x4 q, f;
#pragma unroll
          for (int e = 0; e < 4; ++e) { q[e] = silu_(rq0[e]) * 0.08838834764831845f; f[e] = lbv[e] + (1.f - lbv[e]) * sigmoid_(rf0[e]); }
          *(f32x4*)&qs[st * 128 + sc4] = q; *(f32x4*)&fs[st * 128 + sc4] = f;
#pragma unroll
          for (int e = 0; e < 4; ++e) { q[e] = silu_(rq1[e]) * 0.08838834764831845f; f[e] = lbv[e] + (1.f - lbv[e]) * sigmoid_(rf1[e]); }
          *(f32x4*)&qs[(st + 16) * 128 + sc4] = q; *(f32x4*)&fs[(st + 16) * 128 + sc4] = f;
          if (tid < 256) *(f32x4*)&vs[(tid >> 3) * 32 + ((tid & 7) << 2)] = rv; }
        __syncthreads();
        if (tile + 1 < NTILES) HG_LOAD(tile + 1);
        hgrn_core(qs, fs, vs, yp, S0, S1, S2, S3, tid, p, sl);
        __syncthreads();
#pragma unroll
        for (int j = 0; j < 2; ++j) {
            const int idx = tid + 512 * j, t = idx >> 5, pp = idx & 31;
            const f32x4 a0 = *(const f32x4*)&yp[t * 512 + pp * 16], a1 = *(const f32x4*)&yp[t * 512 + pp * 16 + 4], a2 = *(const f32x4*)&yp[t * 512 + pp * 16 + 8], a3 = *(const f32x4*)&yp[t * 512 + pp * 16 + 12];
            const int row = scan_row(b, d, tile * 32 + t);
            YD[((size_t)(2 * 2 + d) * MALL + row) * 512 + h * 128 + vq * 32 + pp] =
                (((a0.x + a0.y) + (a0.z + a0.w)) + ((a1.x + a1.y) + (a1.z + a1.w))) + (((a2.x + a2.y) + (a2.z + a2.w)) + ((a3.x + a3.y) + (a3.z + a3.w)));
        }
    }
#undef HG_LOAD
}

typedef __bf16 bf16x2_n __attribute__((ext_vector_type(2)));
__device__ __forceinline__ unsigned cvtpk(float lo, float hi) { f32x2 v = {lo, hi}; bf16x2_n b = __builtin_convertvector(v, bf16x2_n); return __builtin_bit_cast(unsigned, b); }
template <int KD, int VN> struct ChunkLds {
    static constexpr int PQ = (KD + 8) * 2;
    static constexpr int PT = 80;
    static constexpr int KM = 0, QM = KM + 16 * PQ, QE = QM + 16 * PQ, KWT = QE + 16 * PQ, G = KWT + KD * PT, VT = G + KD * 4, SIZE = VT + VN * PT;
};
template <int KD, int VN>
__device__ __forceinline__ f32x4 chunk_step(const unsigned char* C, int v0, int fr, int fq, f32x4 (&S)[KD / 16]) {
    using CL = ChunkLds<KD, VN>;
    f32x4 mt = {0.f, 0.f, 0.f, 0.f}, mt1 = {0.f, 0.f, 0.f, 0.f};
#pragma unroll
    for (int ks = 0; ks < KD / 32; ks += 2) {
        const bf16x8_t a = *(const bf16x8_t*)(C + CL::KM + fr * CL::PQ + (32 * ks + 8 * fq) * 2);
        const bf16x8_t b = *(const bf16x8_t*)(C + CL::QM + fr * CL::PQ + (32 * ks + 8 * fq) * 2);
        mt = __builtin_amdgcn_mfma_f32_16x16x32_bf16(a, b, mt, 0, 0, 0);
        const bf16x8_t a1 = *(const bf16x8_t*)(C + CL::KM + fr * CL::PQ + (32 * ks + 32 + 8 * fq) * 2);
        const bf16x8_t b1 = *(const bf16x8_t*)(C + CL::QM + fr * CL::PQ + (32 * ks + 32 + 8 * fq) * 2);
        mt1 = __builtin_amdgcn_mfma_f32_16x16x32_bf16(a1, b1, mt1, 0, 0, 0);
    }
    mt += mt1;
#pragma unroll
    for (int j = 0; j < 4; ++j) if (4 * fq + j > fr) mt[j] = 0.f;
    u32x4 bw; bw.x = cvtpk(mt[0], mt[1]); bw.y = cvtpk(mt[2], mt[3]); bw.z = 0u; bw.w = 0u;
    const u32x2 va = *(const u32x2*)(C + CL::VT + (v0 + fr) * CL::PT + (4 * fq) * 2);
    u32x4 aw; aw.x = va.x; aw.y = va.y; aw.z = 0u; aw.w = 0u;
    f32x4 yi = __builtin_amdgcn_mfma_f32_16x16x32_bf16(__builtin_bit_cast(bf16x8_t, aw), __builtin_bit_cast(bf16x8_t, bw), (f32x4){0.f, 0.f, 0.f, 0.f}, 0, 0, 0);
    f32x4 y = {0.f, 0.f, 0.f, 0.f};
#pragma unroll
    for (int i = 0; i < KD / 32; ++i) {
        u32x4 sa; sa.x = cvtpk(S[2 * i][0], S[2 * i][1]); sa.y = cvtpk(S[2 * i][2], S[2 * i][3]); sa.z = cvtpk(S[2 * i + 1][0], S[2 * i + 1][1]); sa.w = cvtpk(S[2 * i + 1][2], S[2 * i + 1][3]);
        const u32x2 lo = *(const u32x2*)(C + CL::QE + fr * CL::PQ + (32 * i + 4 * fq) * 2), hi = *(const u32x2*)(C + CL::QE + fr * CL::PQ + (32 * i + 16 + 4 * fq) * 2);
        u32x4 qb; qb.x = lo.x; qb.y = lo.y; qb.z = hi.x; qb.w = hi.y;
        y = __builtin_amdgcn_mfma_f32_16x16x32_bf16(__builtin_bit_cast(bf16x8_t, sa), __builtin_bit_cast(bf16x8_t, qb), y, 0, 0, 0);
    }
    y += yi;
    const bf16x8_t bv = *(const bf16x8_t*)(C + CL::VT + (v0 + fr) * CL::PT + (8 * fq) * 2);
#pragma unroll
    for (int i = 0; i < KD / 16; ++i) {
        const f32x4 g4 = *(const f32x4*)(C + CL::G + (16 * i + 4 * fq) * 4);
        const bf16x8_t ak = *(const bf16x8_t*)(C + CL::KWT + (16 * i + fr) * CL::PT + (8 * fq) * 2);
        S[i] = __builtin_amdgcn_mfma_f32_16x16x32_bf16(ak, bv, S[i] * g4, 0, 0, 0);
    }
    return y;
}
template <int KD, int VN, bool LVEC>
__device__ __forceinline__ void build_operands(const float* __restrict__ rq, const float* __restrict__ rk, const float* __restrict__ rL, const float* __restrict__ rv, unsigned char* __restrict__ OP, int t0, int nthr) {
    using CL = ChunkLds<KD, VN>;
    for (int idx = t0; idx < 8 * KD; idx += nthr) {
        const int kq = idx % (KD / 4), t = (idx / (KD / 4)) & 15, c = idx / (4 * KD), k = 4 * kq, row = c * 16 + t;
        const f32x4 q4 = *(const f32x4*)&rq[row * KD + k], k4 = *(const f32x4*)&rk[row * KD + k];
        f32x4 Lt, Lm;
        if (LVEC) { Lt = *(const f32x4*)&rL[row * KD + k]; Lm = *(const f32x4*)&rL[(c * 16 + 7) * KD + k]; } else { const float a_ = rL[row], b_ = rL[c * 16 + 7]; Lt = (f32x4){a_, a_, a_, a_}; Lm = (f32x4){b_, b_, b_, b_}; }
        f32x4 qe, qm, km;
#pragma unroll
        for (int e = 0; e < 4; ++e) { qe[e] = q4[e] * __expf(Lt[e]); qm[e] = q4[e] * __expf(fminf(Lt[e] - Lm[e], 80.f)); km[e] = k4[e] * __expf(fminf(Lm[e] - Lt[e], 80.f)); }
        unsigned char* base = OP + c * CL::SIZE + t * CL::PQ + k * 2;
        u32x2 w; w.x = cvtpk(qe[0], qe[1]); w.y = cvtpk(qe[2], qe[3]); *(u32x2*)(base + CL::QE) = w;
        w.x = cvtpk(qm[0], qm[1]); w.y = cvtpk(qm[2], qm[3]); *(u32x2*)(base + CL::QM) = w;
        w.x = cvtpk(km[0], km[1]); w.y = cvtpk(km[2], km[3]); *(u32x2*)(base + CL::KM) = w;
    }
    for (int idx = t0; idx < 4 * KD; idx += nthr) {
        const int k = idx % KD, oc = (idx / KD) & 1, c = idx / (2 * KD);
        const float Le = LVEC ? rL[(c * 16 + 15) * KD + k] : rL[c * 16 + 15];
        float w[8];
#pragma unroll
        for (int e = 0; e < 8; ++e) { const int row = c * 16 + 8 * oc + e; const float Lt = LVEC ? rL[row * KD + k] : rL[row]; w[e] = rk[row * KD + k] * __expf(Le - Lt); }
        u32x4 o; o.x = cvtpk(w[0], w[1]); o.y = cvtpk(w[2], w[3]); o.z = cvtpk(w[4], w[5]); o.w = cvtpk(w[6], w[7]);
        *(u32x4*)(OP + c * CL::SIZE + CL::KWT + k * CL::PT + oc * 16) = o;
        if (oc == 0) *(float*)(OP + c * CL::SIZE + CL::G + k * 4) = __expf(Le);
    }
    for (int idx = t0; idx < 4 * VN; idx += nthr) {
        const int v = idx % VN, oc = (idx / VN) & 1, c = idx / (2 * VN);
        float w[8];
#pragma unroll
        for (int e = 0; e < 8; ++e) w[e] = rv[(c * 16 + 8 * oc + e) * VN + v];
        u32x4 o; o.x = cvtpk(w[0], w[1]); o.y = cvtpk(w[2], w[3]); o.z = cvtpk(w[4], w[5]); o.w = cvtpk(w[6], w[7]);
        *(u32x4*)(OP + c * CL::SIZE + CL::VT + v * CL::PT + oc * 16) = o;
    }
}
template <int KD, int VN>
__device__ __forceinline__ void zero_operand_pads(unsigned char* OP, int t0, int nthr) {
    using CL = ChunkLds<KD, VN>;
    for (int idx = t0; idx < 2 * (KD + VN) * 2; idx += nthr) {
        const int half = idx & 1, r = (idx >> 1) % (KD + VN), c = (idx >> 1) / (KD + VN);
        unsigned char* row = OP + c * CL::SIZE + (r < KD ? CL::KWT + r * CL::PT : CL::VT + (r - KD) * CL::PT);
        *(u32x4*)(row + 32 + half * 16) = (u32x4){0u, 0u, 0u, 0u};
    }
}
constexpr int L_RAW_Q = 0, L_RAW_K = 16384, L_RAW_L = 32768, L_RAW_V = 49152, L_OP = 65536;

__device__ __forceinline__ void scan_ret_mfma(const Params& P, unsigned char* LB, int c) {
    const int tid = tid_(), lane = tid & 63, wave = __builtin_amdgcn_readfirstlane(tid >> 6), fr = lane & 15, fq = lane >> 4;
    const int vh = c & 1, b = c >> 4, h = (c >> 2) & 3, d = (c >> 1) & 1;
    const float* U = (const float*)(P.ws + WS_U); bf16* YD = (bf16*)(P.ws + WS_YD);
    float* rq = (float*)(LB + L_RAW_Q); float* rk = (float*)(LB + L_RAW_K); float* rL = (float*)(LB + L_RAW_L); float* rv = (float*)(LB + L_RAW_V);
    float* rope = (float*)(LB + L_RAW_L + 1024);
    unsigned char* OP = LB + L_OP;
    const float la = __logf(1.f - exp2f(-5.f - (float)h));
    const int st = tid >> 4, rem = tid & 15, isk = rem >> 3, hs = (rem >> 2) & 1, cc = rem & 3;
    __syncthreads();
    for (int i = tid; i < 1024; i += 512) { const int pos = i >> 4, fi = i & 15; const float inv = exp2f(-(float)fi * 0.83048202372184f); const float rev = ((float)pos * inv) * 0.15915494309189535f;
        rope[2 * i] = __builtin_amdgcn_cosf(rev); rope[2 * i + 1] = __builtin_amdgcn_sinf(rev); }
    if (tid < 32) rL[tid] = (float)((tid & 15) + 1) * la;
    zero_operand_pads<64, 64>(OP, tid, 512);
    f32x4 S[4];
#pragma unroll
    for (int i = 0; i < 4; ++i) S[i] = (f32x4){0.f, 0.f, 0.f, 0.f};
    f32x4 r1, r2, rv0;
    const int qkbase = (isk ? U_RT_K : U_RT_Q) + h * 64 + hs * 32 + 4 * cc;
#define RETM_LOAD(tile) do { const float* ur_ = U + (size_t)scan_row(b, d, (tile) * 32 + st) * NINP; r1 = *(const f32x4*)(ur_ + qkbase); r2 = *(const f32x4*)(ur_ + qkbase + 16); \
        rv0 = *(const f32x4*)(ur_ + U_RT_V + h * 128 + vh * 64 + rem * 4); } while (0)
    RETM_LOAD(0);
    for (int tile = 0; tile < NTILES; ++tile) {
        { f32x4 o1 = r1, o2 = r2;
          if (tile >= TC / 32) {
              const int tok = scan_row(b, d, tile * 32 + st) & (TL - 1); const int pos = hs ? (tok & 63) : (tok >> 6);
              const f32x4 cs0 = *(const f32x4*)&rope[(pos * 16 + 4 * cc) * 2], cs1 = *(const f32x4*)&rope[(pos * 16 + 4 * cc) * 2 + 4];
              const f32x4 cv = {cs0.x, cs0.z, cs1.x, cs1.z}, sv = {cs0.y, cs0.w, cs1.y, cs1.w};
              o1 = r1 * cv - r2 * sv; o2 = r1 * sv + r2 * cv;
          }
          float* dst = isk ? rk : rq; const float scl = isk ? 0.125f : 1.f;
          *(f32x4*)&dst[st * 64 + hs * 32 + 4 * cc] = o1 * scl; *(f32x4*)&dst[st * 64 + hs * 32 + 16 + 4 * cc] = o2 * scl;
          *(f32x4*)&rv[st * 64 + rem * 4] = rv0; }
        __syncthreads();
        if (tile + 1 < NTILES) RETM_LOAD(tile + 1);
        build_operands<64, 64, false>(rq, rk, rL, rv, OP, tid, 512);
        __syncthreads();
        if (wave < 4) {
#pragma unroll
        for (int ch = 0; ch < 2; ++ch) {
            const f32x4 y = chunk_step<64, 64>(OP + ch * ChunkLds<64, 64>::SIZE, wave * 16, fr, fq, S);
            const int row = scan_row(b, d, tile * 32 + ch * 16 + fr);
            { u32x2 w_; w_.x = cvtpk(y[0], y[1]); w_.y = cvtpk(y[2], y[3]); *(u32x2*)(YD + ((size_t)(3 * 2 + d) * MALL + row) * 512 + h * 128 + vh * 64 + wave * 16 + 4 * fq) = w_; }
        }
        }
    }
#undef RETM_LOAD
}

__device__ __forceinline__ void scan_hgrn_mfma(const Params& P, unsigned char* LB, int l, int c) {
    using CL = ChunkLds<128, 64>;
    const int tid = tid_(), lane = tid & 63, wave = __builtin_amdgcn_readfirstlane(tid >> 6), fr = lane & 15, fq = lane >> 4;
    const int vq = c & 1, b = c >> 4, h = (c >> 2) & 3, d = (c >> 1) & 1;
    const float* U = (const float*)(P.ws + WS_U); bf16* YD = (bf16*)(P.ws + WS_YD);
    unsigned char* OP = LB;
    float* tot = (float*)(LB + 58368);
    const int k = 2 * lane, qt = wave & 3, cb = wave >> 2;
    const int vv_ = tid & 63, vqt = wave & 3, vc = wave >> 2;
    f32x2 lb2 = {0.f, 0.f};
    if (l == 1) { const f32x2 g0 = *(const f32x2*)(P.hgrn_lb_logits + (size_t)(d * 2 + 0) * 512 + h * 128 + k), g1 = *(const f32x2*)(P.hgrn_lb_logits + (size_t)(d * 2 + 1) * 512 + h * 128 + k);
        lb2.x = sigmoid_(g1.x - g0.x); lb2.y = sigmoid_(g1.y - g0.y); }
    __syncthreads();
    zero_operand_pads<128, 64>(OP, tid, 512);
    f32x4 S[8];
#pragma unroll
    for (int i = 0; i < 8; ++i) S[i] = (f32x4){0.f, 0.f, 0.f, 0.f};
    f32x2 pq[4], pf[4]; float pv[4] = {0.f, 0.f, 0.f, 0.f};
#define HGM_LOAD(tile) do { const float* ub_ = U + (size_t)scan_row(b, d, (tile) * 32 + cb * 16 + qt * 4) * NINP;     \
        _Pragma("unroll") for (int r_ = 0; r_ < 4; ++r_) { const float* u_ = ub_ + (ptrdiff_t)(d ? -r_ : r_) * NINP; \
        pq[r_] = *(const f32x2*)(u_ + U_HG_Q + h * 128 + k); pf[r_] = *(const f32x2*)(u_ + U_HG_F + d * 512 + h * 128 + k); \
        pv[r_] = u_[U_HG_I + h * 128 + vq * 64 + vv_]; } } while (0)
    HGM_LOAD(0);
    for (int tile = 0; tile < NTILES; ++tile) {
        f32x2 q[4], kk[4], pre[4], suf[4]; float vv[4];
        { f32x2 fc[4];
#pragma unroll
          for (int r = 0; r < 4; ++r) {
              const float eq0 = 1.f + __expf(fminf(-pq[r].x, 40.f)), ef0 = 1.f + __expf(fminf(-pf[r].x, 40.f)), r0_ = __builtin_amdgcn_rcpf(eq0 * ef0);
              const float eq1 = 1.f + __expf(fminf(-pq[r].y, 40.f)), ef1 = 1.f + __expf(fminf(-pf[r].y, 40.f)), r1_ = __builtin_amdgcn_rcpf(eq1 * ef1);
              q[r].x = pq[r].x * (ef0 * r0_) * 0.08838834764831845f; q[r].y = pq[r].y * (ef1 * r1_) * 0.08838834764831845f;
              const float f0 = lb2.x + (1.f - lb2.x) * (eq0 * r0_), f1 = lb2.y + (1.f - lb2.y) * (eq1 * r1_);
              kk[r].x = 1.f - f0; kk[r].y = 1.f - f1; fc[r].x = fmaxf(f0, 1e-4f); fc[r].y = fmaxf(f1, 1e-4f); vv[r] = pv[r];
          }
          pre[0] = fc[0]; pre[1] = pre[0] * fc[1]; pre[2] = pre[1] * fc[2]; pre[3] = pre[2] * fc[3];
          suf[3] = (f32x2){1.f, 1.f}; suf[2] = fc[3]; suf[1] = suf[2] * fc[2]; suf[0] = suf[1] * fc[1]; }
        *(f32x2*)&tot[(cb * 4 + qt) * 128 + k] = pre[3];
        __syncthreads();
        if (tile + 1 < NTILES) HGM_LOAD(tile + 1);
        {
            const f32x2 t0 = *(const f32x2*)&tot[(cb * 4 + 0) * 128 + k], t1 = *(const f32x2*)&tot[(cb * 4 + 1) * 128 + k], t2 = *(const f32x2*)&tot[(cb * 4 + 2) * 128 + k], t3 = *(const f32x2*)&tot[(cb * 4 + 3) * 128 + k];
            const f32x2 Pm = t0 * t1, T23 = t2 * t3;
            unsigned char* C = OP + cb * CL::SIZE;
            float kw0[4], kw1[4];
#pragma unroll
            for (int r = 0; r < 4; ++r) {
                const int t = qt * 4 + r;
                f32x2 R, iR;
                if (qt >= 2) { R = pre[r]; if (qt == 3) R *= t2; iR.x = __builtin_amdgcn_rcpf(R.x); iR.y = __builtin_amdgcn_rcpf(R.y); }
                else { iR = suf[r]; if (qt == 0) iR *= t1; R.x = __builtin_amdgcn_rcpf(iR.x); R.y = __builtin_amdgcn_rcpf(iR.y); }
                const f32x2 Pt = Pm * R;
                unsigned char* p = C + t * CL::PQ + k * 2;
                *(unsigned*)(p + CL::QE) = cvtpk(q[r].x * Pt.x, q[r].y * Pt.y);
                *(unsigned*)(p + CL::QM) = cvtpk(q[r].x * R.x, q[r].y * R.y);
                *(unsigned*)(p + CL::KM) = cvtpk(kk[r].x * iR.x, kk[r].y * iR.y);
                kw0[r] = kk[r].x * T23.x * iR.x; kw1[r] = kk[r].y * T23.y * iR.y;
            }
            u32x2 w; w.x = cvtpk(kw0[0], kw0[1]); w.y = cvtpk(kw0[2], kw0[3]); *(u32x2*)(C + CL::KWT + k * CL::PT + qt * 8) = w;
            w.x = cvtpk(kw1[0], kw1[1]); w.y = cvtpk(kw1[2], kw1[3]); *(u32x2*)(C + CL::KWT + (k + 1) * CL::PT + qt * 8) = w;
            if (qt == 0) *(f32x2*)(C + CL::G + k * 4) = Pm * T23;
            { u32x2 wv; wv.x = cvtpk(vv[0], vv[1]); wv.y = cvtpk(vv[2], vv[3]); *(u32x2*)(OP + vc * CL::SIZE + CL::VT + vv_ * CL::PT + vqt * 8) = wv; }
        }
        __syncthreads();
        if (wave < 4) {
#pragma unroll
            for (int ch = 0; ch < 2; ++ch) {
                const f32x4 y = chunk_step<128, 64>(OP + ch * CL::SIZE, wave * 16, fr, fq, S);
                const int row = scan_row(b, d, tile * 32 + ch * 16 + fr);
                { u32x2 w_; w_.x = cvtpk(y[0], y[1]); w_.y = cvtpk(y[2], y[3]); *(u32x2*)(YD + ((size_t)(2 * 2 + d) * MALL + row) * 512 + h * 128 + vq * 64 + wave * 16 + 4 * fq) = w_; }
            }
        }
    }
#undef HGM_LOAD
}
__device__ __forceinline__ void scan_ssd_mfma(const Params& P, unsigned char* LB, int l, int c) {
    const int tid = tid_(), lane = tid & 63, wave = __builtin_amdgcn_readfirstlane(tid >> 6), fr = lane & 15, fq = lane >> 4;
    const int b = c >> 4, d = (c >> 3) & 1, h = c & 7, g = h >> 2;
    const float* U = (const float*)(P.ws + WS_U); const bf16* XBC = (const bf16*)(P.ws + WS_XBC); bf16* YD = (bf16*)(P.ws + WS_YD);
    float* rq = (float*)(LB + L_RAW_Q); float* rk = (float*)(LB + L_RAW_K); float* rL = (float*)(LB + L_RAW_L); float* lg = (float*)(LB + L_RAW_L + 256); float* rv = (float*)(LB + L_RAW_V);
    unsigned char* OP = LB + L_OP;
    const float dtb = P.ssd_dt_bias[(l * 2 + d) * 8 + h], aneg = -__expf(P.ssd_a_log[(l * 2 + d) * 8 + h]);
    const int st = tid >> 4, sc4 = (tid & 15) << 2;
    __syncthreads();
    zero_operand_pads<64, 64>(OP, tid, 512);
    f32x4 S[4];
#pragma unroll
    for (int i = 0; i < 4; ++i) S[i] = (f32x4){0.f, 0.f, 0.f, 0.f};
    f32x4 px, pB, pC; float pdt;
#define SSM_LOAD(tile) do { const int row_ = scan_row(b, d, (tile) * 32 + st); const bf16* xr_ = XBC + (size_t)row_ * 768; \
        px = ld_bf4(xr_ + h * 64 + sc4); pB = ld_bf4(xr_ + 512 + g * 64 + sc4); pC = ld_bf4(xr_ + 640 + g * 64 + sc4); pdt = U[(size_t)row_ * NINP + U_SSD_DT + d * 8 + h]; } while (0)
    SSM_LOAD(0);
    for (int tile = 0; tile < NTILES; ++tile) {
        { const float delta = softplus_(pdt + dtb); const int o = st * 64 + sc4;
          *(f32x4*)&rv[o] = px; *(f32x4*)&rk[o] = pB * delta; *(f32x4*)&rq[o] = pC;
          if ((tid & 15) == 0) lg[st] = aneg * delta; }
        __syncthreads();
        if (tile + 1 < NTILES) SSM_LOAD(tile + 1);
        if (tid < 32) { const int c0 = tid & 16; float acc = 0.f;
#pragma unroll
            for (int t = 0; t < 16; ++t) { const float v_ = lg[c0 + t]; acc += (c0 + t <= tid) ? v_ : 0.f; }
            rL[tid] = acc; }
        __syncthreads();
        build_operands<64, 64, false>(rq, rk, rL, rv, OP, tid, 512);
        __syncthreads();
        if (wave < 4) {
#pragma unroll
            for (int ch = 0; ch < 2; ++ch) {
                const f32x4 y = chunk_step<64, 64>(OP + ch * ChunkLds<64, 64>::SIZE, wave * 16, fr, fq, S);
                const int row = scan_row(b, d, tile * 32 + ch * 16 + fr);
                { u32x2 w_; w_.x = cvtpk(y[0], y[1]); w_.y = cvtpk(y[2], y[3]); *(u32x2*)(YD + ((size_t)(0 * 2 + d) * MALL + row) * 512 + h * 64 + wave * 16 + 4 * fq) = w_; }
            }
        }
    }
#undef SSM_LOAD
}
__device__ __forceinline__ void scan_lru(const Params& P, float* L, int c) {
    const int tid = tid_(), ch = tid & 63, seg = __builtin_amdgcn_readfirstlane(tid >> 6), b = c >> 3, d = (c >> 2) & 1, cgp = c & 3;
    const float* LA = (const float*)(P.ws + WS_LA) + (size_t)d * MALL * 512 + cgp * 128 + ch; const bf16* LBp = (const bf16*)(P.ws + WS_LB) + (size_t)d * MALL * 512 + cgp * 128 + ch;
    bf16* YD = (bf16*)(P.ws + WS_YD) + (size_t)(1 * 2 + d) * MALL * 512 + cgp * 128 + ch;
    float* car = L;
    const int s0 = seg * 288;
    __syncthreads();
    float h0 = 0.f, h1 = 0.f, ap0 = 1.f, ap1 = 1.f;
#pragma unroll 1
    for (int pass = 0; pass < 2; ++pass) {
        float a0[16], b0[16], c0[16], d0[16];
#pragma unroll
        for (int s = 0; s < 16; ++s) { const size_t r = (size_t)scan_row(b, d, s0 + s) * 512; a0[s] = LA[r]; b0[s] = __builtin_bit_cast(float, (unsigned)LBp[r] << 16); c0[s] = LA[r + 64]; d0[s] = __builtin_bit_cast(float, (unsigned)LBp[r + 64] << 16); }
#pragma unroll 1
        for (int tile = 0; tile < 18; ++tile) {
            float a1[16], b1[16], c1[16], d1[16];
            if (tile + 1 < 18) {
#pragma unroll
                for (int s = 0; s < 16; ++s) { const size_t r = (size_t)scan_row(b, d, s0 + (tile + 1) * 16 + s) * 512; a1[s] = LA[r]; b1[s] = __builtin_bit_cast(float, (unsigned)LBp[r] << 16); c1[s] = LA[r + 64]; d1[s] = __builtin_bit_cast(float, (unsigned)LBp[r + 64] << 16); }
            }
            if (pass == 0) {
#pragma unroll
                for (int s = 0; s < 16; ++s) { h0 = a0[s] * h0 + b0[s]; ap0 *= a0[s]; h1 = c0[s] * h1 + d0[s]; ap1 *= c0[s]; }
            } else {
#pragma unroll
                for (int s = 0; s < 16; ++s) { h0 = a0[s] * h0 + b0[s]; h1 = c0[s] * h1 + d0[s]; const size_t r = (size_t)scan_row(b, d, s0 + tile * 16 + s) * 512; YD[r] = (bf16)f2bf(h0); YD[r + 64] = (bf16)f2bf(h1); }
            }
#pragma unroll
            for (int s = 0; s < 16; ++s) { a0[s] = a1[s]; b0[s] = b1[s]; c0[s] = c1[s]; d0[s] = d1[s]; }
        }
        if (pass == 0) {
            car[(seg * 128 + ch) * 2] = ap0; car[(seg * 128 + ch) * 2 + 1] = h0; car[(seg * 128 + 64 + ch) * 2] = ap1; car[(seg * 128 + 64 + ch) * 2 + 1] = h1;
            __syncthreads();
            float hin0 = 0.f, hin1 = 0.f;
            for (int sg = 0; sg < seg; ++sg) { hin0 = car[(sg * 128 + ch) * 2] * hin0 + car[(sg * 128 + ch) * 2 + 1]; hin1 = car[(sg * 128 + 64 + ch) * 2] * hin1 + car[(sg * 128 + 64 + ch) * 2 + 1]; }
            h0 = hin0; h1 = hin1;
        }
    }
}
__device__ __forceinline__ void scan_phase(const Params& P, float* L, int l) {
    for (int it = bid_(); it < 224; it += gridDim.x) {
        if (it < 64) scan_hgrn_mfma(P, (unsigned char*)L, l, it);
        else if (it < 128) scan_ssd_mfma(P, (unsigned char*)L, l, it - 64);
        else if (it < 192) scan_ret_mfma(P, (unsigned char*)L, it - 128);
        else scan_lru(P, L, it - 192);
    }
}

__device__ __forceinline__ void post_phase(const Params& P, int l, int mrows) {
    const int tid = tid_(), lane = tid & 63, wave = __builtin_amdgcn_readfirstlane(tid >> 6);
    const int gw = bid_() * 8 + wave, NGW = gridDim.x * 8;
    const float* U = (const float*)(P.ws + WS_U); const bf16* YD = (const bf16*)(P.ws + WS_YD); bf16* YC = (bf16*)(P.ws + WS_H);
    for (int row = gw; row < mrows; row += NGW) {
        const float* ur = U + (size_t)row * NINP; bf16* yc = YC + (size_t)row * DM;
#define YDP(m, d) (YD + ((size_t)((m) * 2 + (d)) * MALL + row) * 512)
#define LDY(p) ld_bf4(p)
        {
            f32x4 gg[2]; float ss = 0.f;
#pragma unroll
            for (int j = 0; j < 2; ++j) { const int c = 4 * lane + 256 * j; const float dsk = P.ssd_d[l * 8 + (c >> 6)]; const f32x4 y = LDY(YDP(0, 0) + c) + LDY(YDP(0, 1) + c) + ld_bf4((const bf16*)(P.ws + WS_XBC) + (size_t)row * 768 + c) * dsk; const f32x4 z = *(const f32x4*)(ur + c);
                f32x4 t; t.x = y.x * silu_(z.x); t.y = y.y * silu_(z.y); t.z = y.z * silu_(z.z); t.w = y.w * silu_(z.w); gg[j] = t; ss += dot4(t); }
            const float rs = rsqrtf(wave_sum(ss) * (1.f / 512.f) + EPS);
#pragma unroll
            for (int j = 0; j < 2; ++j) { const int c = 4 * lane + 256 * j; const f32x4 w = *(const f32x4*)(P.ssd_norm_w + (size_t)l * 512 + c); const f32x4 o = gg[j] * rs * w;
                u32x2 pk; pk.x = pk2(o.x, o.y); pk.y = pk2(o.z, o.w); *(u32x2*)(yc + c) = pk; }
        }
        {
#pragma unroll
            for (int j = 0; j < 2; ++j) { const int c = 4 * lane + 256 * j; const f32x4 hh = LDY(YDP(1, 0) + c) + LDY(YDP(1, 1) + c); const f32x4 gb = *(const f32x4*)(ur + U_LRU_G + c);
                f32x4 o; o.x = hh.x * gelu_tanh_(gb.x); o.y = hh.y * gelu_tanh_(gb.y); o.z = hh.z * gelu_tanh_(gb.z); o.w = hh.w * gelu_tanh_(gb.w);
                u32x2 pk; pk.x = pk2(o.x, o.y); pk.y = pk2(o.z, o.w); *(u32x2*)(yc + 512 + c) = pk; }
        }
        {
#pragma unroll
            for (int j = 0; j < 2; ++j) { const int c = 4 * lane + 256 * j; const f32x4 o = LDY(YDP(2, 0) + c) + LDY(YDP(2, 1) + c);
                const float rs = rsqrtf(half_sum(dot4(o)) * (1.f / 128.f) + EPS); const f32x4 w = *(const f32x4*)(P.hgrn_norm_w + (size_t)l * 128 + (c & 127)); const f32x4 gt = *(const f32x4*)(ur + U_HG_G + c);
                f32x4 r; r.x = o.x * rs * w.x * silu_(gt.x); r.y = o.y * rs * w.y * silu_(gt.y); r.z = o.z * rs * w.z * silu_(gt.z); r.w = o.w * rs * w.w * silu_(gt.w);
                u32x2 pk; pk.x = pk2(r.x, r.y); pk.y = pk2(r.z, r.w); *(u32x2*)(yc + 1024 + c) = pk; }
        }
        {
#pragma unroll
            for (int j = 0; j < 2; ++j) { const int c = 4 * lane + 256 * j; const f32x4 o = LDY(YDP(3, 0) + c) + LDY(YDP(3, 1) + c);
                const float rs = rsqrtf(half_sum(dot4(o)) * (1.f / 128.f) + EPS); const f32x4 gt = *(const f32x4*)(ur + U_RT_G + c);
                f32x4 r; r.x = o.x * rs * silu_(gt.x); r.y = o.y * rs * silu_(gt.y); r.z = o.z * rs * silu_(gt.z); r.w = o.w * rs * silu_(gt.w);
                u32x2 pk; pk.x = pk2(r.x, r.y); pk.y = pk2(r.z, r.w); *(u32x2*)(yc + 1536 + c) = pk; }
        }
#undef YDP
    }
}

__global__ void __launch_bounds__(512, 2) mk_fwd(Params Pkarg) {
    extern __shared__ __attribute__((aligned(16))) unsigned char lds_raw[];
    float* L = (float*)lds_raw;
    const __attribute__((address_space(4))) Params* kp = (const __attribute__((address_space(4))) Params*)__builtin_amdgcn_kernarg_segment_ptr();
    const int ph_lo = kp->ph_lo, ph_hi = kp->ph_hi;
    {
        volatile LAS unsigned* st0 = (volatile LAS unsigned*)((LAS unsigned char*)lds_raw + (LDS_BYTES - 128));
        if (threadIdx.x == 0) { st0[0] = 0u; st0[1] = 0u; }
        __syncthreads();
        (void)xcd_barrier_post((unsigned*)kp->ws, st0);
    }
    for (int ph = ph_lo; ph < ph_hi; ++ph) {
        asm volatile("" : "+s"(kp));
#if defined(__HIP_DEVICE_COMPILE__)
        const Params P = *kp;
#else
        const Params P = Pkarg;
#endif
        unsigned char* ws = P.ws;
#ifdef PROBE_DUP
        const int kk_ = ph < 2 ? 100 + ph : (ph - 2) % 12;
        const int nrep_ = (kk_ == PROBE_DUP || kk_ == PROBE_DUP2) ? 2 : 1;
        for (int rep_ = 0; rep_ < nrep_; ++rep_) { if (rep_) cg::this_grid().sync();
#endif
        if (ph == 0) prologue_phase(P, L);
        else if (ph == 1) rowwise_phase(P, MALL, true, 0, 0, 0, 0.f, false, 0, 0, 0, 1);
        else {
            const int q = ph - 2, l = q / 12, k = q % 12;
            const int Mg = (l == 1 && k >= 6) ? MLAT : MALL;
            if (k == 0 || k == 9) {
                const int lf = l * 2 + (k == 9);
                pg8::Gemm g{(const pg8::bf16_t*)(ws + WS_H), (const pg8::bf16_t*)(ws + WS_W13) + (size_t)lf * NUP * DM, Mg, NUP, DM, DM};
                pg8::StaticOrder S; S.init(Mg, NUP, (int)gridDim.x, bid_());
                pg8::EpiSwiGLU E{(pg8::bf16_t*)(ws + WS_U), FF};
                pg8::gemm_phase<pg8::EpiSwiGLU, pg8::StaticOrder, true, true>((LAS unsigned char*)lds_raw, g, S, E);
            } else if (k == 1 || k == 10 || k == 3 || k == 7) {
                const pg8::bf16_t* A; const pg8::bf16_t* Bt; int N, K; float* O;
                if (k == 3) { A = (const pg8::bf16_t*)(ws + WS_H); Bt = (const pg8::bf16_t*)(ws + WS_WIN) + (size_t)l * NINP * DM; N = NINP; K = DM; O = (float*)(ws + WS_U); }
                else if (k == 7) { A = (const pg8::bf16_t*)(ws + WS_H); Bt = (const pg8::bf16_t*)(ws + WS_WOUT) + (size_t)l * DM * DM; N = DM; K = DM; O = (float*)(ws + WS_Y); }
                else { const int lf = l * 2 + (k == 10); A = (const pg8::bf16_t*)(ws + WS_U); Bt = (const pg8::bf16_t*)(ws + WS_W2) + (size_t)lf * DM * FF; N = DM; K = FF; O = (float*)(ws + WS_Y); }
                const bool splitk = (k != 3) && (Mg == MALL);
                const int M1 = splitk ? MLAT : Mg;
                { pg8::Gemm g{A, Bt, M1, N, K, K};
                  pg8::Order2 S; S.so.init(M1, N, (int)gridDim.x, bid_()); S.one = 0; S.valid = 1; S.u1.pm = 0; S.u1.pn = 0;
                  pg8::EpiF32 E{O, N, (k != 3) ? 1 : 0};
                  pg8::gemm_phase<pg8::EpiF32, pg8::Order2, true, true>((LAS unsigned char*)lds_raw, g, S, E); }
                if (splitk) {
                    for (int c = bid_(); c < 256; c += (int)gridDim.x) {
                        const int u = c >> 3, ks = c & 7, nt2 = K >> 7;
                        const int kt0 = 2 * ((ks * nt2) >> 3), kt1 = 2 * (((ks + 1) * nt2) >> 3);
                        pg8::Gemm g{A + kt0 * 64, Bt + kt0 * 64, MALL, N, (kt1 - kt0) * 64, K};
                        pg8::Order2 S; S.so.init(MALL, N, 1, 0); S.one = 1; S.valid = 1; S.u1.pm = 32 + (u >> 3); S.u1.pn = u & 7;
                        pg8::EpiF32 E{(float*)((bf16*)(ws + WS_YD) + (size_t)ks * MCTX * DM - (size_t)MLAT * DM), N, 1};
                        pg8::gemm_phase<pg8::EpiF32, pg8::Order2, true, true>((LAS unsigned char*)lds_raw, g, S, E);
                    }
                }
            } else if (k == 2) rowwise_phase(P, MALL, false, l, 0, 2, 0.5f, false, l, 1, 3, 4);
            else if (k == 8) rowwise_phase(P, Mg, false, l, 1, 5, 1.0f, false, l, 2, 6, 7);
            else if (k == 11) rowwise_phase(P, Mg, false, l, 2, 8, 0.5f, l == 1, l + 1, 0, 0, 1);
            else if (k == 4) prep_phase(P, L, l);
            else if (k == 5) scan_phase(P, L, l);
            else post_phase(P, l, Mg);
        }
#ifdef PROBE_DUP
        }
#endif
        if (ph + 1 < ph_hi) {
            if (ph == 0) cg::this_grid().sync();
            else { XcdBarrier xb; xb.bar = (unsigned*)ws; xb.x = xb_xcc_id(); xb.st = (volatile LAS unsigned*)((LAS unsigned char*)lds_raw + (LDS_BYTES - 128)); xcd_barrier(xb); }
        }
    }
}

extern "C" void kernel_launch(void* const* d_in, const int* in_sizes, int n_in, void* d_out, int out_size, void* d_ws, size_t ws_size, hipStream_t stream) {
    static int grid = 0;
    if (grid == 0) {
        if (n_in != 28 || out_size != MLAT * DM || ws_size < WS_END) { fprintf(stderr, "kernel_launch: unexpected shapes (n_in %d out %d ws %zu need %zu)\n", n_in, out_size, ws_size, (size_t)WS_END); grid = -1; return; }
        int dev = 0, cus = 0, per_cu = 0;
        (void)hipGetDevice(&dev); (void)hipDeviceGetAttribute(&cus, hipDeviceAttributeMultiprocessorCount, dev);
        if (hipFuncSetAttribute((const void*)mk_fwd, hipFuncAttributeMaxDynamicSharedMemorySize, LDS_BYTES) != hipSuccess) { fprintf(stderr, "kernel_launch: hipFuncSetAttribute failed\n"); grid = -1; return; }
        if (hipOccupancyMaxActiveBlocksPerMultiprocessor(&per_cu, (const void*)mk_fwd, 512, LDS_BYTES) != hipSuccess || per_cu < 1) { fprintf(stderr, "kernel_launch: occupancy query says %d\n", per_cu); per_cu = 1; }
        (void)hipGetLastError();
        grid = cus * per_cu;
    }
    if (grid < 0) return;
    (void)hipMemsetAsync(d_ws, 0, 16384, stream);
    Params p{};
    const float** pp = (const float**)&p;
    for (int i = 0; i < 28; ++i) pp[i] = (const float*)d_in[i];
    p.out = (float*)d_out; p.ws = (unsigned char*)d_ws;
#if MK_SINGLE
    p.ph_lo = 0; p.ph_hi = NPHASES;
    void* args[] = {&p};
    hipError_t e = hipLaunchCooperativeKernel((const void*)mk_fwd, dim3(grid), dim3(512), args, LDS_BYTES, stream);
    if (e != hipSuccess) fprintf(stderr, "cooperative launch failed: %s (grid %d)\n", hipGetErrorString(e), grid);
#else
    for (int ph = 0; ph < NPHASES; ++ph) { p.ph_lo = ph; p.ph_hi = ph + 1; hipLaunchKernelGGL(mk_fwd, dim3(grid), dim3(512), LDS_BYTES, stream, p); }
#endif
}
```

Baseline: 4.026 ms.

## Permute input-projection columns and store output gates as bf16 in separate buffer

```diff
diff --git a/kernel.hip b/kernel.hip
--- a/kernel.hip
+++ b/kernel.hip
@@ -163,17 +163,23 @@
 typedef unsigned u32x2 __attribute__((ext_vector_type(2)));
 typedef short bf16x8_t __attribute__((ext_vector_type(8)));
 constexpr int DM = 2048, NB = 4, TL = 2048, TC = 256, MLAT = NB * TL, MCTX = NB * TC, MALL = MLAT + MCTX;
-constexpr int FF = 5632, NUP = 2 * FF, NIN = 6416, NINP = 6656, NMODV = 9 * DM;
+constexpr int FF = 5632, NUP = 2 * FF, NIN = 6416, NINP_W = 6656, NMODV = 9 * DM;
 constexpr int TSTEPS = TL + TC, NTILES = TSTEPS / 32;
 constexpr float EPS = 1e-6f;
-constexpr int U_SSD_XBC = 512, U_SSD_DT = 1280, U_LRU_X = 1296, U_LRU_G = 1808;
-constexpr int U_HG_Q = 2320, U_HG_F = 2832, U_HG_I = 3856, U_HG_G = 4368;
-constexpr int U_RT_Q = 4880, U_RT_K = 5136, U_RT_V = 5392, U_RT_G = 5904;
+constexpr int NUF = 4608, NUG = 2048;
+constexpr int U_SSD_XBC = 0, U_SSD_DT = 768, U_LRU_X = 784;
+constexpr int U_HG_Q = 1296, U_HG_F = 1808, U_HG_I = 2832;
+constexpr int U_RT_Q = 3344, U_RT_K = 3600, U_RT_V = 3856;
+constexpr int G_SSD_Z = 0, G_LRU_G = 512, G_HG_G = 1024, G_RT_G = 1536;
+constexpr int U_LRU_G = 0, U_HG_G = 0, U_RT_G = 0;
+__host__ __device__ constexpr int u_newpos(int n) {
+    return n < 512 ? NUF + n : n < 1296 ? n - 512 : n < 1808 ? 784 + (n - 1296) : n < 2320 ? NUF + 512 + (n - 1808) : n < 4368 ? 1296 + (n - 2320)
+         : n < 4880 ? NUF + 1024 + (n - 4368) : n < 5904 ? 3344 + (n - 4880) : n < 6416 ? NUF + 1536 + (n - 5904) : 4368 + (n - 6416); }
 constexpr int NPHASES = 26;
 constexpr int LDS_BYTES = 147456;
 constexpr size_t MiB = 1u << 20;
 constexpr size_t WS_MOD = 1 * MiB, WS_W13 = 2 * MiB, WS_W2 = 178 * MiB, WS_WIN = 266 * MiB, WS_WOUT = 318 * MiB, WS_X = 334 * MiB, WS_H = 406 * MiB,
-                 WS_Y = 442 * MiB, WS_U = 514 * MiB, WS_XBC = 748 * MiB, WS_LA = 775 * MiB, WS_LB = 811 * MiB, WS_YD = 847 * MiB, WS_END = 991 * MiB;
+                 WS_Y = 442 * MiB, WS_U = 514 * MiB, WS_XBC = 748 * MiB, WS_LA = 775 * MiB, WS_LB = 811 * MiB, WS_YD = 847 * MiB, WS_END = 991 * MiB, WS_UG = 682 * MiB;
 
 struct Params {
     const float *x, *c, *ctx, *c_ctx, *w_mod, *b_mod, *norm_pre, *norm_post, *ffn_w1, *ffn_w3, *ffn_w2, *w_in, *w_out,
@@ -299,11 +305,12 @@
 };
 struct EpiF32 {
     static constexpr bool PERM = false, AFTER_DRAIN = false;
-    float* O; int ldc; int asbf;
+    float* O; int ldc; int asbf; bf16_t* O2; int ldc2, split_pn;
     __device__ __forceinline__ void operator()(const f32x4 (&acc)[2][2][4][2], const Unit& u, int wr, int wc, int fr, int fq) const {
-        const int row0 = u.pm * BM + wr * 64 + fr, col0 = u.pn * BM + wc * 32 + 4 * fq;
-        if (asbf) {
-            bf16_t* Ob = (bf16_t*)O;
+        const bool sec = split_pn > 0 && u.pn >= split_pn;
+        const int row0 = u.pm * BM + wr * 64 + fr, col0 = (sec ? u.pn - split_pn : u.pn) * BM + wc * 32 + 4 * fq;
+        if (asbf || sec) {
+            bf16_t* Ob = sec ? O2 : (bf16_t*)O; const int ldc = sec ? ldc2 : this->ldc;
 #pragma unroll
             for (int ai = 0; ai < 2; ++ai)
 #pragma unroll
@@ -355,7 +362,7 @@
     for (int j = 0; j < 8; ++j) {
         const int n = (lane >> 3) + 8 * j; const float* s = scr + (8 * c) * 65 + n;
         u32x4 o; o.x = pk2(s[0], s[65]); o.y = pk2(s[2 * 65], s[3 * 65]); o.z = pk2(s[4 * 65], s[5 * 65]); o.w = pk2(s[6 * 65], s[7 * 65]);
-        const int dn = n0 + n; int row = dn; if (mode) row = ((dn >> 7) << 8) + (dn & 127) + (mode == 2 ? 128 : 0);
+        const int dn = n0 + n; int row = dn; if (mode == 3) row = u_newpos(dn); else if (mode) row = ((dn >> 7) << 8) + (dn & 127) + (mode == 2 ? 128 : 0);
         *(u32x4*)(WT + (size_t)row * K + k0 + 8 * c) = o;
     }
     LDS_WAIT();
@@ -411,7 +418,7 @@
             else transpose_item64(P.ffn_w2 + (size_t)lf * FF * DM, FF, DM, W2 + (size_t)lf * DM * FF, 0, scr, item, lane);
         } else {
             r -= I_FFN;
-            if (r < 2 * I_IN) { const int l = r / I_IN, item = r % I_IN; transpose_item64(P.w_in + (size_t)l * DM * NIN, DM, NIN, WIN + (size_t)l * NINP * DM, 0, scr, item, lane); }
+            if (r < 2 * I_IN) { const int l = r / I_IN, item = r % I_IN; transpose_item64(P.w_in + (size_t)l * DM * NIN, DM, NIN, WIN + (size_t)l * NINP_W * DM, 3, scr, item, lane); }
             else { r -= 2 * I_IN; const int l = r / I_OUT, item = r % I_OUT; transpose_item64(P.w_out + (size_t)l * DM * DM, DM, DM, WOUT + (size_t)l * DM * DM, 0, scr, item, lane); }
         }
     }
@@ -484,7 +491,7 @@
     int t, len; if (row < MLAT) { t = row & (TL - 1); len = TL; } else { t = (row - MLAT) & (TC - 1); len = TC; }
     f32x4 acc = *(const f32x4*)cb;
 #pragma unroll
-    for (int j = 0; j < 4; ++j) { const int tt = t + j - 1; if (tt >= 0 && tt < len) { const f32x4 xx = *(const f32x4*)(U + (size_t)(row + j - 1) * NINP + col); const f32x4 w = *(const f32x4*)(cw + j * C); acc += xx * w; } }
+    for (int j = 0; j < 4; ++j) { const int tt = t + j - 1; if (tt >= 0 && tt < len) { const f32x4 xx = *(const f32x4*)(U + (size_t)(row + j - 1) * NUF + col); const f32x4 w = *(const f32x4*)(cw + j * C); acc += xx * w; } }
     return acc;
 }
 __device__ __forceinline__ void prep_phase(const Params& P, float* L, int l) {
@@ -495,12 +502,12 @@
           const int chunk = idx / 192, c4 = (idx - chunk * 192) << 2, row0 = chunk * 16;
           int t0, len; if (row0 < MLAT) { t0 = row0 & (TL - 1); len = TL; } else { t0 = (row0 - MLAT) & (TC - 1); len = TC; }
           const f32x4 w0 = *(const f32x4*)(cw + c4), w1 = *(const f32x4*)(cw + 768 + c4), w2 = *(const f32x4*)(cw + 2 * 768 + c4), w3 = *(const f32x4*)(cw + 3 * 768 + c4), bb = *(const f32x4*)(cb + c4);
-          const float* up = U + (size_t)row0 * NINP + U_SSD_XBC + c4;
+          const float* up = U + (size_t)row0 * NUF + U_SSD_XBC + c4;
           const f32x4 z4 = {0.f, 0.f, 0.f, 0.f};
-          f32x4 xm1 = (t0 > 0) ? *(const f32x4*)(up - NINP) : z4, x0 = *(const f32x4*)up, x1 = *(const f32x4*)(up + NINP);
+          f32x4 xm1 = (t0 > 0) ? *(const f32x4*)(up - NUF) : z4, x0 = *(const f32x4*)up, x1 = *(const f32x4*)(up + NUF);
 #pragma unroll
           for (int r = 0; r < 16; ++r) {
-              const f32x4 x2 = (t0 + r + 2 < len) ? *(const f32x4*)(up + (size_t)(r + 2) * NINP) : z4;
+              const f32x4 x2 = (t0 + r + 2 < len) ? *(const f32x4*)(up + (size_t)(r + 2) * NUF) : z4;
               f32x4 v = bb + xm1 * w0 + x0 * w1 + x1 * w2 + x2 * w3;
               v.x = silu_(v.x); v.y = silu_(v.y); v.z = silu_(v.z); v.w = silu_(v.w);
               { u32x2 w_; w_.x = pk2(v.x, v.y); w_.y = pk2(v.z, v.w); *(u32x2*)(XBC + (size_t)(row0 + r) * 768 + c4) = w_; }
@@ -615,7 +622,7 @@
     f32x4 rx, rB, rC, ra, rb; float rdt;
 #define SSD_LOAD(tile) do { const int row_ = scan_row(b, d, (tile) * 32 + st); const float* xr_ = XBC + (size_t)row_ * 768; \
         rx = *(const f32x4*)(xr_ + h * 64 + sc4); rB = *(const f32x4*)(xr_ + 512 + g * 64 + sc4); rC = *(const f32x4*)(xr_ + 640 + g * 64 + sc4); \
-        rdt = U[(size_t)row_ * NINP + U_SSD_DT + d * 8 + h]; \
+        rdt = U[(size_t)row_ * NUF + U_SSD_DT + d * 8 + h]; \
         ra = *(const f32x4*)(LA + ((size_t)d * MALL + row_) * 512 + h * 64 + sc4); rb = *(const f32x4*)(LB + ((size_t)d * MALL + row_) * 512 + h * 64 + sc4); } while (0)
     __syncthreads();
     SSD_LOAD(0);
@@ -651,7 +658,7 @@
     f32x2 S0 = {0.f, 0.f}, S1 = {0.f, 0.f}, S2 = {0.f, 0.f}, S3 = {0.f, 0.f};
     f32x4 r1, r2, rv;
     const int qkbase = (isk ? U_RT_K : U_RT_Q) + h * 64 + hs * 32 + 4 * cc;
-#define RET_LOAD(tile) do { const float* ur_ = U + (size_t)scan_row(b, d, (tile) * 32 + st) * NINP; r1 = *(const f32x4*)(ur_ + qkbase); r2 = *(const f32x4*)(ur_ + qkbase + 16); \
+#define RET_LOAD(tile) do { const float* ur_ = U + (size_t)scan_row(b, d, (tile) * 32 + st) * NUF; r1 = *(const f32x4*)(ur_ + qkbase); r2 = *(const f32x4*)(ur_ + qkbase + 16); \
         rv = *(const f32x4*)(ur_ + U_RT_V + h * 128 + vh * 64 + sc4); } while (0)
     RET_LOAD(0);
     for (int tile = 0; tile < NTILES; ++tile) {
@@ -689,10 +696,10 @@
         lbv.x = sigmoid_(g1.x - g0.x); lbv.y = sigmoid_(g1.y - g0.y); lbv.z = sigmoid_(g1.z - g0.z); lbv.w = sigmoid_(g1.w - g0.w); }
     f32x2 S0 = {0.f, 0.f}, S1 = {0.f, 0.f}, S2 = {0.f, 0.f}, S3 = {0.f, 0.f};
     f32x4 rq0, rq1, rf0, rf1, rv = {0.f, 0.f, 0.f, 0.f};
-#define HG_LOAD(tile) do { const float* u0_ = U + (size_t)scan_row(b, d, (tile) * 32 + st) * NINP; const float* u1_ = U + (size_t)scan_row(b, d, (tile) * 32 + st + 16) * NINP; \
+#define HG_LOAD(tile) do { const float* u0_ = U + (size_t)scan_row(b, d, (tile) * 32 + st) * NUF; const float* u1_ = U + (size_t)scan_row(b, d, (tile) * 32 + st + 16) * NUF; \
         rq0 = *(const f32x4*)(u0_ + U_HG_Q + h * 128 + sc4); rq1 = *(const f32x4*)(u1_ + U_HG_Q + h * 128 + sc4); \
         rf0 = *(const f32x4*)(u0_ + U_HG_F + d * 512 + h * 128 + sc4); rf1 = *(const f32x4*)(u1_ + U_HG_F + d * 512 + h * 128 + sc4); \
-        if (tid < 256) rv = *(const f32x4*)(U + (size_t)scan_row(b, d, (tile) * 32 + (tid >> 3)) * NINP + U_HG_I + h * 128 + vq * 32 + ((tid & 7) << 2)); } while (0)
+        if (tid < 256) rv = *(const f32x4*)(U + (size_t)scan_row(b, d, (tile) * 32 + (tid >> 3)) * NUF + U_HG_I + h * 128 + vq * 32 + ((tid & 7) << 2)); } while (0)
     __syncthreads();
     HG_LOAD(0);
     for (int tile = 0; tile < NTILES; ++tile) {
@@ -830,7 +837,7 @@
     for (int i = 0; i < 4; ++i) S[i] = (f32x4){0.f, 0.f, 0.f, 0.f};
     f32x4 r1, r2, rv0;
     const int qkbase = (isk ? U_RT_K : U_RT_Q) + h * 64 + hs * 32 + 4 * cc;
-#define RETM_LOAD(tile) do { const float* ur_ = U + (size_t)scan_row(b, d, (tile) * 32 + st) * NINP; r1 = *(const f32x4*)(ur_ + qkbase); r2 = *(const f32x4*)(ur_ + qkbase + 16); \
+#define RETM_LOAD(tile) do { const float* ur_ = U + (size_t)scan_row(b, d, (tile) * 32 + st) * NUF; r1 = *(const f32x4*)(ur_ + qkbase); r2 = *(const f32x4*)(ur_ + qkbase + 16); \
         rv0 = *(const f32x4*)(ur_ + U_RT_V + h * 128 + vh * 64 + rem * 4); } while (0)
     RETM_LOAD(0);
     for (int tile = 0; tile < NTILES; ++tile) {
@@ -878,10 +885,9 @@
 #pragma unroll
     for (int i = 0; i < 8; ++i) S[i] = (f32x4){0.f, 0.f, 0.f, 0.f};
     f32x2 pq[4], pf[4]; float pv[4] = {0.f, 0.f, 0.f, 0.f};
-#define HGM_LOAD(tile) do { const float* ub_ = U + (size_t)scan_row(b, d, (tile) * 32 + cb * 16 + qt * 4) * NINP;     \
-        _Pragma("unroll") for (int r_ = 0; r_ < 4; ++r_) { const float* u_ = ub_ + (ptrdiff_t)(d ? -r_ : r_) * NINP; \
-        pq[r_] = *(const f32x2*)(u_ + U_HG_Q + h * 128 + k); pf[r_] = *(const f32x2*)(u_ + U_HG_F + d * 512 + h * 128 + k); \
-        pv[r_] = u_[U_HG_I + h * 128 + vq * 64 + vv_]; } } while (0)
+#define HGM_LOAD(tile) do { _Pragma("unroll") for (int r_ = 0; r_ < 4; ++r_) { const float* u_ = U + (size_t)scan_row(b, d, (tile) * 32 + cb * 16 + qt * 4 + r_) * NUF; \
+        pq[r_] = *(const f32x2*)(u_ + U_HG_Q + h * 128 + k); pf[r_] = *(const f32x2*)(u_ + U_HG_F + d * 512 + h * 128 + k); } \
+        { _Pragma("unroll") for (int r_ = 0; r_ < 4; ++r_) pv[r_] = U[(size_t)scan_row(b, d, (tile) * 32 + vc * 16 + vqt * 4 + r_) * NUF + U_HG_I + h * 128 + vq * 64 + vv_]; } } while (0)
     HGM_LOAD(0);
     for (int tile = 0; tile < NTILES; ++tile) {
         f32x2 q[4], kk[4], pre[4], suf[4]; float vv[4];
@@ -949,7 +955,7 @@
     for (int i = 0; i < 4; ++i) S[i] = (f32x4){0.f, 0.f, 0.f, 0.f};
     f32x4 px, pB, pC; float pdt;
 #define SSM_LOAD(tile) do { const int row_ = scan_row(b, d, (tile) * 32 + st); const bf16* xr_ = XBC + (size_t)row_ * 768; \
-        px = ld_bf4(xr_ + h * 64 + sc4); pB = ld_bf4(xr_ + 512 + g * 64 + sc4); pC = ld_bf4(xr_ + 640 + g * 64 + sc4); pdt = U[(size_t)row_ * NINP + U_SSD_DT + d * 8 + h]; } while (0)
+        px = ld_bf4(xr_ + h * 64 + sc4); pB = ld_bf4(xr_ + 512 + g * 64 + sc4); pC = ld_bf4(xr_ + 640 + g * 64 + sc4); pdt = U[(size_t)row_ * NUF + U_SSD_DT + d * 8 + h]; } while (0)
     SSM_LOAD(0);
     for (int tile = 0; tile < NTILES; ++tile) {
         { const float delta = softplus_(pdt + dtb); const int o = st * 64 + sc4;
@@ -1028,13 +1034,13 @@
     const int gw = bid_() * 8 + wave, NGW = gridDim.x * 8;
     const float* U = (const float*)(P.ws + WS_U); const bf16* YD = (const bf16*)(P.ws + WS_YD); bf16* YC = (bf16*)(P.ws + WS_H);
     for (int row = gw; row < mrows; row += NGW) {
-        const float* ur = U + (size_t)row * NINP; bf16* yc = YC + (size_t)row * DM;
+        const bf16* ug = (const bf16*)(P.ws + WS_UG) + (size_t)row * NUG; bf16* yc = YC + (size_t)row * DM;
 #define YDP(m, d) (YD + ((size_t)((m) * 2 + (d)) * MALL + row) * 512)
 #define LDY(p) ld_bf4(p)
         {
             f32x4 gg[2]; float ss = 0.f;
 #pragma unroll
-            for (int j = 0; j < 2; ++j) { const int c = 4 * lane + 256 * j; const float dsk = P.ssd_d[l * 8 + (c >> 6)]; const f32x4 y = LDY(YDP(0, 0) + c) + LDY(YDP(0, 1) + c) + ld_bf4((const bf16*)(P.ws + WS_XBC) + (size_t)row * 768 + c) * dsk; const f32x4 z = *(const f32x4*)(ur + c);
+            for (int j = 0; j < 2; ++j) { const int c = 4 * lane + 256 * j; const float dsk = P.ssd_d[l * 8 + (c >> 6)]; const f32x4 y = LDY(YDP(0, 0) + c) + LDY(YDP(0, 1) + c) + ld_bf4((const bf16*)(P.ws + WS_XBC) + (size_t)row * 768 + c) * dsk; const f32x4 z = ld_bf4(ug + G_SSD_Z + c);
                 f32x4 t; t.x = y.x * silu_(z.x); t.y = y.y * silu_(z.y); t.z = y.z * silu_(z.z); t.w = y.w * silu_(z.w); gg[j] = t; ss += dot4(t); }
             const float rs = rsqrtf(wave_sum(ss) * (1.f / 512.f) + EPS);
 #pragma unroll
@@ -1043,21 +1049,21 @@
         }
         {
 #pragma unroll
-            for (int j = 0; j < 2; ++j) { const int c = 4 * lane + 256 * j; const f32x4 hh = LDY(YDP(1, 0) + c) + LDY(YDP(1, 1) + c); const f32x4 gb = *(const f32x4*)(ur + U_LRU_G + c);
+            for (int j = 0; j < 2; ++j) { const int c = 4 * lane + 256 * j; const f32x4 hh = LDY(YDP(1, 0) + c) + LDY(YDP(1, 1) + c); const f32x4 gb = ld_bf4(ug + G_LRU_G + c);
                 f32x4 o; o.x = hh.x * gelu_tanh_(gb.x); o.y = hh.y * gelu_tanh_(gb.y); o.z = hh.z * gelu_tanh_(gb.z); o.w = hh.w * gelu_tanh_(gb.w);
                 u32x2 pk; pk.x = pk2(o.x, o.y); pk.y = pk2(o.z, o.w); *(u32x2*)(yc + 512 + c) = pk; }
         }
         {
 #pragma unroll
             for (int j = 0; j < 2; ++j) { const int c = 4 * lane + 256 * j; const f32x4 o = LDY(YDP(2, 0) + c) + LDY(YDP(2, 1) + c);
-                const float rs = rsqrtf(half_sum(dot4(o)) * (1.f / 128.f) + EPS); const f32x4 w = *(const f32x4*)(P.hgrn_norm_w + (size_t)l * 128 + (c & 127)); const f32x4 gt = *(const f32x4*)(ur + U_HG_G + c);
+                const float rs = rsqrtf(half_sum(dot4(o)) * (1.f / 128.f) + EPS); const f32x4 w = *(const f32x4*)(P.hgrn_norm_w + (size_t)l * 128 + (c & 127)); const f32x4 gt = ld_bf4(ug + G_HG_G + c);
                 f32x4 r; r.x = o.x * rs * w.x * silu_(gt.x); r.y = o.y * rs * w.y * silu_(gt.y); r.z = o.z * rs * w.z * silu_(gt.z); r.w = o.w * rs * w.w * silu_(gt.w);
                 u32x2 pk; pk.x = pk2(r.x, r.y); pk.y = pk2(r.z, r.w); *(u32x2*)(yc + 1024 + c) = pk; }
         }
         {
 #pragma unroll
             for (int j = 0; j < 2; ++j) { const int c = 4 * lane + 256 * j; const f32x4 o = LDY(YDP(3, 0) + c) + LDY(YDP(3, 1) + c);
-                const float rs = rsqrtf(half_sum(dot4(o)) * (1.f / 128.f) + EPS); const f32x4 gt = *(const f32x4*)(ur + U_RT_G + c);
+                const float rs = rsqrtf(half_sum(dot4(o)) * (1.f / 128.f) + EPS); const f32x4 gt = ld_bf4(ug + G_RT_G + c);
                 f32x4 r; r.x = o.x * rs * silu_(gt.x); r.y = o.y * rs * silu_(gt.y); r.z = o.z * rs * silu_(gt.z); r.w = o.w * rs * silu_(gt.w);
                 u32x2 pk; pk.x = pk2(r.x, r.y); pk.y = pk2(r.z, r.w); *(u32x2*)(yc + 1536 + c) = pk; }
         }
@@ -1102,14 +1108,14 @@
                 pg8::gemm_phase<pg8::EpiSwiGLU, pg8::StaticOrder, true, true>((LAS unsigned char*)lds_raw, g, S, E);
             } else if (k == 1 || k == 10 || k == 3 || k == 7) {
                 const pg8::bf16_t* A; const pg8::bf16_t* Bt; int N, K; float* O;
-                if (k == 3) { A = (const pg8::bf16_t*)(ws + WS_H); Bt = (const pg8::bf16_t*)(ws + WS_WIN) + (size_t)l * NINP * DM; N = NINP; K = DM; O = (float*)(ws + WS_U); }
+                if (k == 3) { A = (const pg8::bf16_t*)(ws + WS_H); Bt = (const pg8::bf16_t*)(ws + WS_WIN) + (size_t)l * NINP_W * DM; N = NINP_W; K = DM; O = (float*)(ws + WS_U); }
                 else if (k == 7) { A = (const pg8::bf16_t*)(ws + WS_H); Bt = (const pg8::bf16_t*)(ws + WS_WOUT) + (size_t)l * DM * DM; N = DM; K = DM; O = (float*)(ws + WS_Y); }
                 else { const int lf = l * 2 + (k == 10); A = (const pg8::bf16_t*)(ws + WS_U); Bt = (const pg8::bf16_t*)(ws + WS_W2) + (size_t)lf * DM * FF; N = DM; K = FF; O = (float*)(ws + WS_Y); }
                 const bool splitk = (k != 3) && (Mg == MALL);
                 const int M1 = splitk ? MLAT : Mg;
                 { pg8::Gemm g{A, Bt, M1, N, K, K};
                   pg8::Order2 S; S.so.init(M1, N, (int)gridDim.x, bid_()); S.one = 0; S.valid = 1; S.u1.pm = 0; S.u1.pn = 0;
-                  pg8::EpiF32 E{O, N, (k != 3) ? 1 : 0};
+                  pg8::EpiF32 E{O, (k == 3) ? NUF : N, (k != 3) ? 1 : 0, (pg8::bf16_t*)(ws + WS_UG), NUG, (k == 3) ? NUF / 256 : 0};
                   pg8::gemm_phase<pg8::EpiF32, pg8::Order2, true, true>((LAS unsigned char*)lds_raw, g, S, E); }
                 if (splitk) {
                     for (int c = bid_(); c < 256; c += (int)gridDim.x) {
@@ -1117,7 +1123,7 @@
                         const int kt0 = 2 * ((ks * nt2) >> 3), kt1 = 2 * (((ks + 1) * nt2) >> 3);
                         pg8::Gemm g{A + kt0 * 64, Bt + kt0 * 64, MALL, N, (kt1 - kt0) * 64, K};
                         pg8::Order2 S; S.so.init(MALL, N, 1, 0); S.one = 1; S.valid = 1; S.u1.pm = 32 + (u >> 3); S.u1.pn = u & 7;
-                        pg8::EpiF32 E{(float*)((bf16*)(ws + WS_YD) + (size_t)ks * MCTX * DM - (size_t)MLAT * DM), N, 1};
+                        pg8::EpiF32 E{(float*)((bf16*)(ws + WS_YD) + (size_t)ks * MCTX * DM - (size_t)MLAT * DM), N, 1, nullptr, 0, 0};
                         pg8::gemm_phase<pg8::EpiF32, pg8::Order2, true, true>((LAS unsigned char*)lds_raw, g, S, E);
                     }
                 }
```

Result: no change. 4.006 ms (-0.5%).
